# Kernel tuning notes

Measured on AMD Instinct MI355X. Metric: run time of the kernel, lower is better.

Reference implementation:

```python
"""One inference step of a hybrid streaming encoder (1 layer), serving two request groups with shared weights.

Layer (pre-norm, plain residual adds):
  h = RMSNorm(x)
  z = h @ w_in   (one combined input projection, columns partitioned into
                  [diff q | diff k | diff v | mla q-latent | mla kv-latent | mla rope key | gate_diff | gate_mla])
  branch A: differential attention (8 heads, two 64-d softmax maps per head, 128-d values, learned lambda,
            per-head RMSNorm * (1 - lambda_init)), T5 relative-position bias on both maps, chunk-causal mask
  branch B: multi-head latent attention (16 heads, q/kv low-rank latents, decoupled rotary key), chunk-causal mask
  each branch projected to D_MODEL, merged by per-channel sigmoid gates, then one output projection
  x = x + merged ; x = x + W_down relu(W_up RMSNorm(x))^2 ; final RMSNorm.
Chunk-causal: frame t reads every frame s with s // CHUNK <= t // CHUNK.

Inputs:
  x_prompt (BATCH, SEQ, D_MODEL)               first chunks of new streams, positions 0..SEQ-1
  x_sample (DEC_BATCH, DEC_SEQ, D_MODEL)       next frames of running streams, positions PAST_LEN..PAST_LEN+DEC_SEQ-1
  cache_diff_k   (DEPTH, DEC_BATCH, PAST_LEN, DIFF_HEADS, 2*DIFF_HEAD_DIM)   k1|k2 rows
  cache_diff_v   (DEPTH, DEC_BATCH, PAST_LEN, DIFF_HEADS, DIFF_V_DIM)
  cache_mla_ckv  (DEPTH, DEC_BATCH, PAST_LEN, MLA_KV_LORA)                   normalised kv latent
  cache_mla_krope(DEPTH, DEC_BATCH, PAST_LEN, MLA_ROPE_DIM)                  rotated decoupled key
  weights (per-layer arrays carry a leading DEPTH axis; rel_bias shared by all layers)

Output tuple:
  (y_prompt (BATCH, SEQ, D_MODEL), y_sample (DEC_BATCH, DEC_SEQ, D_MODEL),
   new_diff_k_prompt (DEPTH, BATCH, SEQ, DIFF_HEADS, 2*DIFF_HEAD_DIM),
   new_diff_v_prompt (DEPTH, BATCH, SEQ, DIFF_HEADS, DIFF_V_DIM),
   new_mla_ckv_prompt (DEPTH, BATCH, SEQ, MLA_KV_LORA),
   new_mla_krope_prompt (DEPTH, BATCH, SEQ, MLA_ROPE_DIM),
   new_diff_k_sample (DEPTH, DEC_BATCH, DEC_SEQ, DIFF_HEADS, 2*DIFF_HEAD_DIM),
   new_diff_v_sample (DEPTH, DEC_BATCH, DEC_SEQ, DIFF_HEADS, DIFF_V_DIM),
   new_mla_ckv_sample (DEPTH, DEC_BATCH, DEC_SEQ, MLA_KV_LORA),
   new_mla_krope_sample (DEPTH, DEC_BATCH, DEC_SEQ, MLA_ROPE_DIM))
"""
import math
import jax
import jax.numpy as jnp
from jax import lax

D_MODEL = 1024
BATCH = 32
SEQ = 2048
DEPTH = 1
DEC_BATCH = 8
DEC_SEQ = 16
PAST_LEN = 4096

CHUNK = 64
Q_BLOCK = 128
DIFF_HEADS = 8
DIFF_HEAD_DIM = 64
DIFF_V_DIM = 2 * DIFF_HEAD_DIM
MLA_HEADS = 16
MLA_NOPE_DIM = 64
MLA_ROPE_DIM = 32
MLA_V_DIM = 64
MLA_Q_LORA = 256
MLA_KV_LORA = 256
D_FF = 4 * D_MODEL
NUM_BUCKETS = 32
MAX_DISTANCE = 128
ROPE_THETA = 10000.0
EPS = 1e-6
NEG_INF = -1e30

DIFF_QK_W = DIFF_HEADS * 2 * DIFF_HEAD_DIM
DIFF_V_W = DIFF_HEADS * DIFF_V_DIM
IN_COLS = 2 * DIFF_QK_W + DIFF_V_W + MLA_Q_LORA + MLA_KV_LORA + MLA_ROPE_DIM + 2 * D_MODEL


def _in_splits():
    sizes = (DIFF_QK_W, DIFF_QK_W, DIFF_V_W, MLA_Q_LORA, MLA_KV_LORA, MLA_ROPE_DIM, D_MODEL, D_MODEL)
    out, acc = [], 0
    for s in sizes[:-1]:
        acc += s
        out.append(acc)
    return tuple(out)


def _rmsnorm(x, g):
    xf = x.astype(jnp.float32)
    y = xf * lax.rsqrt(jnp.mean(xf * xf, axis=-1, keepdims=True) + EPS) * g.astype(jnp.float32)
    return y.astype(x.dtype)


def _rope(x, pos):
    r = x.shape[-1]
    half = r // 2
    inv = jnp.power(ROPE_THETA, -jnp.arange(half, dtype=jnp.float32) * 2.0 / r)
    ang = pos.astype(jnp.float32)[:, None] * inv[None, :]
    ang = ang.reshape((ang.shape[0],) + (1,) * (x.ndim - 3) + (half,))
    cos, sin = jnp.cos(ang), jnp.sin(ang)
    xf = x.astype(jnp.float32)
    x1, x2 = xf[..., :half], xf[..., half:]
    return jnp.concatenate([x1 * cos - x2 * sin, x2 * cos + x1 * sin], axis=-1).astype(x.dtype)


def _t5_bias(q_pos, k_pos, table):
    rel = k_pos[None, :] - q_pos[:, None]
    half = NUM_BUCKETS // 2
    max_exact = half // 2
    n = jnp.abs(rel)
    nf = jnp.maximum(n, max_exact).astype(jnp.float32)
    large = max_exact + (jnp.log(nf / max_exact) / math.log(MAX_DISTANCE / max_exact)
                         * (half - max_exact)).astype(jnp.int32)
    large = jnp.minimum(large, half - 1)
    bucket = jnp.where(rel > 0, half, 0) + jnp.where(n < max_exact, n, large)
    return jnp.transpose(table[bucket].astype(jnp.float32), (2, 0, 1))


def _chunk_mask(q_pos, k_pos):
    return (k_pos // CHUNK)[None, :] <= (q_pos // CHUNK)[:, None]


def _sweep_queries(fn, qs, q_pos):
    t = q_pos.shape[0]
    if t <= Q_BLOCK:
        return fn(*qs, q_pos)
    nb = t // Q_BLOCK

    def to_blocks(a):
        return jnp.moveaxis(a.reshape((a.shape[0], nb, Q_BLOCK) + a.shape[2:]), 1, 0)

    out = lax.map(lambda args: fn(*args[0], args[1]),
                  (tuple(to_blocks(a) for a in qs), q_pos.reshape(nb, Q_BLOCK)))
    out = jnp.moveaxis(out, 0, 1)
    return out.reshape((out.shape[0], t) + out.shape[3:])


def _diff_attention(q, k_all, v_all, q_pos, k_pos, rel_bias, lam, subln, lambda_init):
    b, kl = k_all.shape[0], k_all.shape[1]
    k = k_all.reshape(b, kl, DIFF_HEADS, 2, DIFF_HEAD_DIM)
    scale = DIFF_HEAD_DIM ** -0.5

    def block(qb, qp):
        s = jnp.einsum('bqhnd,bkhnd->bnhqk', qb, k).astype(jnp.float32) * scale
        s = s + _t5_bias(qp, k_pos, rel_bias)[None, None]
        s = jnp.where(_chunk_mask(qp, k_pos)[None, None, None], s, NEG_INF)
        p = jax.nn.softmax(s, axis=-1)
        a = (p[:, 0] - lam * p[:, 1]).astype(v_all.dtype)
        return jnp.einsum('bhqk,bkhe->bqhe', a, v_all)

    o = _sweep_queries(block, (q,), q_pos)
    return _rmsnorm(o, subln) * (1.0 - lambda_init)


def _mla_attention(q_lat, q_rope, ckv_all, kr_all, q_pos, k_pos):
    scale = (MLA_NOPE_DIM + MLA_ROPE_DIM) ** -0.5

    def block(ql, qr, qp):
        s = (jnp.einsum('bqhc,bkc->bhqk', ql, ckv_all)
             + jnp.einsum('bqhr,bkr->bhqk', qr, kr_all)).astype(jnp.float32) * scale
        s = jnp.where(_chunk_mask(qp, k_pos)[None, None], s, NEG_INF)
        p = jax.nn.softmax(s, axis=-1).astype(ckv_all.dtype)
        return jnp.einsum('bhqk,bkc->bqhc', p, ckv_all)

    return _sweep_queries(block, (q_lat, q_rope), q_pos)


def _layer(x, q_pos, k_pos, past, layer_idx, rel_bias, norm_mix, w_in, lam_q1, lam_k1, lam_q2, lam_k2,
           diff_subln, mla_q_norm, mla_w_uq, mla_kv_norm, mla_w_uk, mla_w_uv, w_o_diff, w_o_mla, w_out,
           norm_mlp, w_up, w_down):
    b, t, _ = x.shape
    h = _rmsnorm(x, norm_mix)
    z = jnp.einsum('btd,dc->btc', h, w_in)
    q_d, k_d, v_d, c_q, c_kv, k_r, g_d, g_m = jnp.split(z, _in_splits(), axis=-1)

    k_new = k_d.reshape(b, t, DIFF_HEADS, 2 * DIFF_HEAD_DIM)
    v_new = v_d.reshape(b, t, DIFF_HEADS, DIFF_V_DIM)
    ckv_new = _rmsnorm(c_kv, mla_kv_norm)
    kr_new = _rope(k_r, q_pos)
    if past is None:
        k_all, v_all, ckv_all, kr_all = k_new, v_new, ckv_new, kr_new
    else:
        k_all = jnp.concatenate([past[0], k_new], axis=1)
        v_all = jnp.concatenate([past[1], v_new], axis=1)
        ckv_all = jnp.concatenate([past[2], ckv_new], axis=1)
        kr_all = jnp.concatenate([past[3], kr_new], axis=1)

    lambda_init = 0.8 - 0.6 * math.exp(-0.3 * layer_idx)
    lam = (jnp.exp(jnp.sum(lam_q1.astype(jnp.float32) * lam_k1.astype(jnp.float32)))
           - jnp.exp(jnp.sum(lam_q2.astype(jnp.float32) * lam_k2.astype(jnp.float32))) + lambda_init)
    q = q_d.reshape(b, t, DIFF_HEADS, 2, DIFF_HEAD_DIM)
    diff_out = _diff_attention(q, k_all, v_all, q_pos, k_pos, rel_bias, lam, diff_subln, lambda_init)

    cq = _rmsnorm(c_q, mla_q_norm)
    qm = jnp.einsum('btc,chd->bthd', cq, mla_w_uq)
    q_nope, q_rope = qm[..., :MLA_NOPE_DIM], _rope(qm[..., MLA_NOPE_DIM:], q_pos)
    q_lat = jnp.einsum('bthd,chd->bthc', q_nope, mla_w_uk)
    o_lat = _mla_attention(q_lat, q_rope, ckv_all, kr_all, q_pos, k_pos)
    mla_out = jnp.einsum('bthc,chd->bthd', o_lat, mla_w_uv)

    o_d = jnp.einsum('bthe,hed->btd', diff_out, w_o_diff)
    o_m = jnp.einsum('bthe,hed->btd', mla_out, w_o_mla)
    merged = jax.nn.sigmoid(g_d) * o_d + jax.nn.sigmoid(g_m) * o_m
    x = x + jnp.einsum('btd,de->bte', merged, w_out)

    u = jax.nn.relu(jnp.einsum('btd,df->btf', _rmsnorm(x, norm_mlp), w_up))
    x = x + jnp.einsum('btf,fd->btd', u * u, w_down)
    return x, (k_new, v_new, ckv_new, kr_new)


def setup_inputs(seed: int = 0) -> dict:
    key = jax.random.key(seed)
    ks = jax.random.split(key, 32)

    def nrm(k, shape, scale):
        return jax.random.normal(k, shape, dtype=jnp.float32) * scale

    def gain(k, shape):
        return 1.0 + nrm(k, shape, 0.05)

    L = DEPTH
    return {
        'x_prompt': nrm(ks[0], (BATCH, SEQ, D_MODEL), 1.0),
        'x_sample': nrm(ks[1], (DEC_BATCH, DEC_SEQ, D_MODEL), 1.0),
        'cache_diff_k': nrm(ks[2], (L, DEC_BATCH, PAST_LEN, DIFF_HEADS, 2 * DIFF_HEAD_DIM), 1.0),
        'cache_diff_v': nrm(ks[3], (L, DEC_BATCH, PAST_LEN, DIFF_HEADS, DIFF_V_DIM), 1.0),
        'cache_mla_ckv': nrm(ks[4], (L, DEC_BATCH, PAST_LEN, MLA_KV_LORA), 1.0),
        'cache_mla_krope': nrm(ks[5], (L, DEC_BATCH, PAST_LEN, MLA_ROPE_DIM), 1.0),
        'rel_bias': nrm(ks[6], (NUM_BUCKETS, DIFF_HEADS), 0.5),
        'norm_mix': gain(ks[7], (L, D_MODEL)),
        'w_in': nrm(ks[8], (L, D_MODEL, IN_COLS), D_MODEL ** -0.5),
        'lam_q1': nrm(ks[9], (L, DIFF_HEAD_DIM), 0.1),
        'lam_k1': nrm(ks[10], (L, DIFF_HEAD_DIM), 0.1),
        'lam_q2': nrm(ks[11], (L, DIFF_HEAD_DIM), 0.1),
        'lam_k2': nrm(ks[12], (L, DIFF_HEAD_DIM), 0.1),
        'diff_subln': gain(ks[13], (L, DIFF_V_DIM)),
        'mla_q_norm': gain(ks[14], (L, MLA_Q_LORA)),
        'mla_w_uq': nrm(ks[15], (L, MLA_Q_LORA, MLA_HEADS, MLA_NOPE_DIM + MLA_ROPE_DIM), MLA_Q_LORA ** -0.5),
        'mla_kv_norm': gain(ks[16], (L, MLA_KV_LORA)),
        'mla_w_uk': nrm(ks[17], (L, MLA_KV_LORA, MLA_HEADS, MLA_NOPE_DIM), MLA_KV_LORA ** -0.5),
        'mla_w_uv': nrm(ks[18], (L, MLA_KV_LORA, MLA_HEADS, MLA_V_DIM), MLA_KV_LORA ** -0.5),
        'w_o_diff': nrm(ks[19], (L, DIFF_HEADS, DIFF_V_DIM, D_MODEL), DIFF_V_W ** -0.5),
        'w_o_mla': nrm(ks[20], (L, MLA_HEADS, MLA_V_DIM, D_MODEL), (MLA_HEADS * MLA_V_DIM) ** -0.5),
        'w_out': nrm(ks[21], (L, D_MODEL, D_MODEL), D_MODEL ** -0.5),
        'norm_mlp': gain(ks[22], (L, D_MODEL)),
        'w_up': nrm(ks[23], (L, D_MODEL, D_FF), D_MODEL ** -0.5),
        'w_down': nrm(ks[24], (L, D_FF, D_MODEL), D_FF ** -0.5),
        'norm_final': gain(ks[25], (D_MODEL,)),
    }


def reference(x_prompt, x_sample, cache_diff_k, cache_diff_v, cache_mla_ckv, cache_mla_krope, rel_bias,
              norm_mix, w_in, lam_q1, lam_k1, lam_q2, lam_k2, diff_subln, mla_q_norm, mla_w_uq, mla_kv_norm,
              mla_w_uk, mla_w_uv, w_o_diff, w_o_mla, w_out, norm_mlp, w_up, w_down, norm_final):
    past_len = cache_diff_k.shape[2]
    pos_p = jnp.arange(x_prompt.shape[1], dtype=jnp.int32)
    pos_s = past_len + jnp.arange(x_sample.shape[1], dtype=jnp.int32)
    kpos_s = jnp.arange(past_len + x_sample.shape[1], dtype=jnp.int32)

    xp, xs = x_prompt, x_sample
    rows_p, rows_s = [], []
    for l in range(DEPTH):
        lw = (norm_mix[l], w_in[l], lam_q1[l], lam_k1[l], lam_q2[l], lam_k2[l], diff_subln[l], mla_q_norm[l],
              mla_w_uq[l], mla_kv_norm[l], mla_w_uk[l], mla_w_uv[l], w_o_diff[l], w_o_mla[l], w_out[l],
              norm_mlp[l], w_up[l], w_down[l])
        xp, rp = _layer(xp, pos_p, pos_p, None, l, rel_bias, *lw)
        past = (cache_diff_k[l], cache_diff_v[l], cache_mla_ckv[l], cache_mla_krope[l])
        xs, rs = _layer(xs, pos_s, kpos_s, past, l, rel_bias, *lw)
        rows_p.append(rp)
        rows_s.append(rs)

    y_prompt = _rmsnorm(xp, norm_final)
    y_sample = _rmsnorm(xs, norm_final)
    new_diff_k_prompt = jnp.stack([r[0] for r in rows_p])
    new_diff_v_prompt = jnp.stack([r[1] for r in rows_p])
    new_mla_ckv_prompt = jnp.stack([r[2] for r in rows_p])
    new_mla_krope_prompt = jnp.stack([r[3] for r in rows_p])
    new_diff_k_sample = jnp.stack([r[0] for r in rows_s])
    new_diff_v_sample = jnp.stack([r[1] for r in rows_s])
    new_mla_ckv_sample = jnp.stack([r[2] for r in rows_s])
    new_mla_krope_sample = jnp.stack([r[3] for r in rows_s])
    return (y_prompt, y_sample, new_diff_k_prompt, new_diff_v_prompt, new_mla_ckv_prompt, new_mla_krope_prompt,
            new_diff_k_sample, new_diff_v_sample, new_mla_ckv_sample, new_mla_krope_sample)
```

## Files before the change

### kernel.hip

```cpp
#include <hip/hip_runtime.h>
#include <hip/hip_cooperative_groups.h>
#include <cstdio>
#include <cstdint>
namespace cg = cooperative_groups;
namespace pg8 {
#define PG8_LAS __attribute__((address_space(3)))
typedef unsigned short bf16_t;
typedef short bf16x8 __attribute__((ext_vector_type(8)));
typedef float f32x4 __attribute__((ext_vector_type(4)));
typedef unsigned u32x4 __attribute__((ext_vector_type(4)));
constexpr int BM = 256, BK = 64, HALF = 128, HTB = HALF * BK * 2  , STAGE_BYTES = 8 * HTB, NXCD = 8, WGM = 8;

__host__ __device__ __forceinline__ int lds_byte(int r, int c) { const int st = (r >> 4) * 2 + (c >> 5), rr = r & 15, cc = c & 31, ob = rr * 64 + cc * 2; return st * 1024 + (ob ^ (((ob >> 9) & 1) << 5)); }
__host__ __device__ __forceinline__ void stage_rc(int b, int& R, int& C) { const int st = b / 1024, sb = b % 1024, swz = sb ^ (((sb >> 9) & 1) << 5); R = (st >> 1) * 16 + swz / 64; C = (st & 1) * 32 + (swz % 64) / 2; }
__host__ __device__ __forceinline__ int perm32(int rho) { const int n = rho >> 4, i = rho & 15; return 8 * (i >> 2) + 4 * n + (i & 3); }

struct Unit { int pm, pn; };
struct Gemm { const bf16_t* A; const bf16_t* Bt; int M, N, K; };

struct StaticOrder {
    int nM, nN, nwg, G, c;
    __host__ __device__ void init(int M, int N, int G_, int c_) { nM = M / BM; nN = N / BM; nwg = nM * nN; G = G_; c = c_; }
    __host__ __device__ bool next(int i, Unit& u) const {
        const long L = (long)i * G + c; if (L >= nwg) return false;
        int wgid = (int)L; { const int q = nwg / NXCD, r = nwg % NXCD, xcd = wgid % NXCD, off = wgid / NXCD; wgid = (xcd < r ? xcd * (q + 1) : r * (q + 1) + (xcd - r) * q) + off; }
        const int nig = WGM * nN, gid = wgid / nig, fm = gid * WGM, gsz = (nM - fm) < WGM ? (nM - fm) : WGM;
        u.pm = fm + ((wgid % nig) % gsz); u.pn = (wgid % nig) / gsz; return true;
    }
    __device__ __forceinline__ void a_ready(const Unit&) const {}
    __device__ __forceinline__ void done(const Unit&) const {}
};

__device__ __forceinline__ unsigned cvt_pk_bf16(float lo, float hi) { unsigned r; asm volatile("v_cvt_pk_bf16_f32 %0, %1, %2" : "=v"(r) : "v"(lo), "v"(hi)); return r; }
typedef float f32x2 __attribute__((ext_vector_type(2)));
template <class Epi, class Sched, bool ALIGN_EPI = false, bool SP2 = false>
__device__ __forceinline__ void gemm_phase(PG8_LAS unsigned char* lds, const Gemm g, const Sched& S, const Epi& E) {
    int tid_ = threadIdx.x; asm volatile("" : "+v"(tid_));
    const int tid = tid_, wid = __builtin_amdgcn_readfirstlane(tid >> 6), lane = tid & 63, wr = wid >> 2, wc = wid & 3, fr = lane & 15, fq = lane >> 4;
    const int K = g.K, nt = K / BK;
    unsigned voffA[2], voffB[2];
#pragma unroll
    for (int i = 0; i < 2; ++i) { int R, C; stage_rc(tid * 16 + i * 8192, R, C); const int Rb = Epi::PERM ? ((R & ~31) + perm32(R & 31)) : R;
        voffA[i] = (unsigned)(R * K + C) * 2u; voffB[i] = (unsigned)(Rb * K + C) * 2u; }
    const size_t kstep = (size_t)(BK * 2);
    const size_t hstep = (size_t)HALF * K * 2;
    const size_t tstep = 2 * hstep;
    const unsigned ldsw = (unsigned)wid * 1024u;
    const int aoff = lds_byte(wr * 64 + fr, fq * 8), boff = lds_byte(wc * 32 + fr, fq * 8);
#define PG8_SA(b, h) (((b) * 2 + (h)) * HTB)
#define PG8_SB(b, h) ((4 + (b) * 2 + (h)) * HTB)
#define PG8_STAGE(bufoff, gbase, voff) do { _Pragma("unroll") for (int _i = 0; _i < 2; ++_i) \
        __builtin_amdgcn_global_load_lds((const unsigned*)((const char*)(gbase) + (voff)[_i]), (PG8_LAS unsigned*)(lds + (bufoff) + ldsw + _i * 8192), 16, 0, 0); } while (0)
#define PG8_LDA(dst, b, h) do { _Pragma("unroll") for (int m = 0; m < 4; ++m) _Pragma("unroll") for (int k = 0; k < 2; ++k) dst[m][k] = *(const PG8_LAS bf16x8*)(lds + PG8_SA(b, h) + aoff + m * 2048 + k * 1024); } while (0)
#define PG8_LDB(dst, b, h) do { _Pragma("unroll") for (int n = 0; n < 2; ++n) _Pragma("unroll") for (int k = 0; k < 2; ++k) dst[n][k] = *(const PG8_LAS bf16x8*)(lds + PG8_SB(b, h) + boff + n * 2048 + k * 1024); } while (0)
#define PG8_MMA(ai, bj, At, Bt) do { __builtin_amdgcn_s_setprio(1); _Pragma("unroll") for (int m = 0; m < 4; ++m) _Pragma("unroll") for (int n = 0; n < 2; ++n) _Pragma("unroll") for (int k = 0; k < 2; ++k) \
        acc[ai][bj][m][n] = __builtin_amdgcn_mfma_f32_16x16x32_bf16(Bt[n][k], At[m][k], acc[ai][bj][m][n], 0, 0, 0); __builtin_amdgcn_s_setprio(0); } while (0)
#define PG8_WAIT_V(n) asm volatile("s_waitcnt vmcnt(" #n ")" ::: "memory")
#define PG8_WAIT_L(n) asm volatile("s_waitcnt lgkmcnt(" #n ")" ::: "memory")
#define PG8_BAR __builtin_amdgcn_s_barrier()
#define PG8_SCHED __builtin_amdgcn_sched_barrier(0)
    Unit cur, nxt; int ui = 0;
    if (!S.next(0, cur)) return;
    f32x4 acc[2][2][4][2];
#pragma unroll
    for (int a = 0; a < 2; ++a)
#pragma unroll
        for (int b = 0; b < 2; ++b)
#pragma unroll
            for (int m = 0; m < 4; ++m)
#pragma unroll
                for (int n = 0; n < 2; ++n) acc[a][b][m][n] = (f32x4){0.f, 0.f, 0.f, 0.f};
    bf16x8 At[4][2], B0[2][2], B1[2][2];
    const char* cA = (const char*)g.A + (size_t)cur.pm * tstep; const char* cB = (const char*)g.Bt + (size_t)cur.pn * tstep;
    S.a_ready(cur);
    if constexpr (SP2) {
        PG8_STAGE(PG8_SB(0, 0), cB, voffB); PG8_STAGE(PG8_SB(0, 1), cB + hstep, voffB); PG8_STAGE(PG8_SA(0, 0), cA, voffA); PG8_STAGE(PG8_SA(0, 1), cA + hstep, voffA);
        if (wr == 1) PG8_BAR;
        PG8_WAIT_V(2); PG8_BAR;
        PG8_STAGE(PG8_SB(1, 0), cB + kstep, voffB); PG8_STAGE(PG8_SA(1, 0), cA + kstep, voffA); PG8_STAGE(PG8_SB(1, 1), cB + hstep + kstep, voffB);
        PG8_WAIT_V(6); PG8_BAR;
    } else {
        PG8_STAGE(PG8_SB(0, 0), cB, voffB); PG8_STAGE(PG8_SA(0, 0), cA, voffA); PG8_STAGE(PG8_SB(0, 1), cB + hstep, voffB); PG8_STAGE(PG8_SA(0, 1), cA + hstep, voffA);
        if (wr == 1) PG8_BAR;
        PG8_WAIT_V(4); PG8_BAR;
        PG8_STAGE(PG8_SB(1, 0), cB + kstep, voffB); PG8_STAGE(PG8_SA(1, 0), cA + kstep, voffA); PG8_STAGE(PG8_SB(1, 1), cB + hstep + kstep, voffB);
        PG8_WAIT_V(6); PG8_BAR;
    }
    for (;;) {
        const bool has_next = S.next(ui + 1, nxt);
        const char* nA = has_next ? (const char*)g.A + (size_t)nxt.pm * tstep : cA; const char* nB = has_next ? (const char*)g.Bt + (size_t)nxt.pn * tstep : cB;
        for (int t = 0; t < nt; t += 2) {
            const bool last = (t == nt - 2);
            const char* a1 = cA + (size_t)(t + 1) * kstep;
            const char* a2 = last ? nA : cA + (size_t)(t + 2) * kstep; const char* b2 = last ? nB : cB + (size_t)(t + 2) * kstep;
            const char* a3 = a2 + kstep; const char* b3 = b2 + kstep;
            if (last && has_next) S.a_ready(nxt);
            if constexpr (SP2) {
            PG8_LDB(B0, 0, 0); PG8_LDB(B1, 0, 1); PG8_SCHED; PG8_LDA(At, 0, 0); PG8_STAGE(PG8_SA(1, 1), a1 + hstep, voffA);
            PG8_WAIT_V(8); PG8_WAIT_L(0); PG8_BAR; PG8_MMA(0, 0, At, B0); PG8_MMA(0, 1, At, B1); PG8_BAR; PG8_SCHED;
            PG8_LDA(At, 0, 1); PG8_STAGE(PG8_SB(0, 0), b2, voffB); PG8_STAGE(PG8_SB(0, 1), b2 + hstep, voffB); PG8_STAGE(PG8_SA(0, 0), a2, voffA);
            PG8_WAIT_V(8); PG8_WAIT_L(0); PG8_BAR; PG8_MMA(1, 0, At, B0); PG8_MMA(1, 1, At, B1); PG8_BAR; PG8_SCHED;
            PG8_LDB(B0, 1, 0); PG8_LDB(B1, 1, 1); PG8_SCHED; PG8_LDA(At, 1, 0); PG8_STAGE(PG8_SA(0, 1), a2 + hstep, voffA);
            PG8_WAIT_V(8); PG8_WAIT_L(0); PG8_BAR; PG8_MMA(0, 0, At, B0); PG8_MMA(0, 1, At, B1); PG8_BAR; PG8_SCHED;
            PG8_LDA(At, 1, 1); PG8_STAGE(PG8_SB(1, 0), b3, voffB); PG8_STAGE(PG8_SB(1, 1), b3 + hstep, voffB); PG8_STAGE(PG8_SA(1, 0), a3, voffA);
            PG8_WAIT_V(8); PG8_WAIT_L(0); PG8_BAR; PG8_MMA(1, 0, At, B0); PG8_MMA(1, 1, At, B1); PG8_BAR; PG8_SCHED;
            } else {
            PG8_LDB(B0, 0, 0); PG8_SCHED; PG8_LDA(At, 0, 0); PG8_STAGE(PG8_SA(1, 1), a1 + hstep, voffA);
            PG8_WAIT_L(8); PG8_BAR; PG8_WAIT_L(0); PG8_MMA(0, 0, At, B0); PG8_BAR; PG8_SCHED;
            PG8_LDB(B1, 0, 1); PG8_STAGE(PG8_SB(0, 0), b2, voffB);
            PG8_BAR; PG8_WAIT_L(0); PG8_MMA(0, 1, At, B1); PG8_BAR;
            PG8_LDA(At, 0, 1); PG8_STAGE(PG8_SA(0, 0), a2, voffA);
            PG8_BAR; PG8_WAIT_L(0); PG8_MMA(1, 0, At, B0); PG8_BAR; PG8_SCHED;
            PG8_STAGE(PG8_SB(0, 1), b2 + hstep, voffB);
            PG8_WAIT_V(6); PG8_BAR; PG8_MMA(1, 1, At, B1); PG8_BAR;
            PG8_LDB(B0, 1, 0); PG8_SCHED; PG8_LDA(At, 1, 0); PG8_STAGE(PG8_SA(0, 1), a2 + hstep, voffA);
            PG8_WAIT_L(8); PG8_BAR; PG8_WAIT_L(0); PG8_MMA(0, 0, At, B0); PG8_BAR; PG8_SCHED;
            PG8_LDB(B1, 1, 1); PG8_STAGE(PG8_SB(1, 0), b3, voffB);
            PG8_BAR; PG8_WAIT_L(0); PG8_MMA(0, 1, At, B1); PG8_BAR;
            PG8_LDA(At, 1, 1); PG8_STAGE(PG8_SA(1, 0), a3, voffA);
            PG8_BAR; PG8_WAIT_L(0); PG8_MMA(1, 0, At, B0); PG8_BAR; PG8_SCHED;
            PG8_STAGE(PG8_SB(1, 1), b3 + hstep, voffB);
            PG8_WAIT_V(6); PG8_BAR; PG8_MMA(1, 1, At, B1); PG8_BAR;
            }
        }
        if constexpr (ALIGN_EPI) { if (wr == 0) PG8_BAR; }
        if constexpr (!Epi::AFTER_DRAIN) { E(acc, cur, wr, wc, fr, fq); S.done(cur); }
        if (!has_next) break;
#pragma unroll
        for (int a = 0; a < 2; ++a)
#pragma unroll
            for (int b = 0; b < 2; ++b)
#pragma unroll
                for (int m = 0; m < 4; ++m)
#pragma unroll
                    for (int n = 0; n < 2; ++n) acc[a][b][m][n] = (f32x4){0.f, 0.f, 0.f, 0.f};
        cur = nxt; cA = nA; cB = nB; ++ui;
        if constexpr (ALIGN_EPI) { if (wr == 1) PG8_BAR; }
    }
    PG8_WAIT_V(0);
    if constexpr (!ALIGN_EPI) { if (wr == 0) PG8_BAR; }
    PG8_BAR;
    if constexpr (Epi::AFTER_DRAIN) { E.fused(acc, cur, wr, wc, fr, fq, lds, wid, lane); S.done(cur); }
#undef PG8_SA
#undef PG8_SB
#undef PG8_STAGE
#undef PG8_LDA
#undef PG8_LDB
#undef PG8_MMA
#undef PG8_WAIT_V
#undef PG8_WAIT_L
#undef PG8_BAR
#undef PG8_SCHED
}
}

#define LAS __attribute__((address_space(3)))
typedef unsigned short bf16;
typedef float f32x4 __attribute__((ext_vector_type(4)));
typedef float f32x2 __attribute__((ext_vector_type(2)));
typedef float f32x16 __attribute__((ext_vector_type(16)));
typedef short bf16x8 __attribute__((ext_vector_type(8)));
typedef short s16x4 __attribute__((ext_vector_type(4)));
typedef unsigned u32x4 __attribute__((ext_vector_type(4)));
typedef unsigned u32x2 __attribute__((ext_vector_type(2)));

constexpr int DM = 1024, NB = 32, TS = 2048, SB = 8, ST = 16, PAST = 4096;
constexpr int NPG = 2;
constexpr int RG = NB * TS / NPG;
constexpr int GBATCH = NB / NPG;
constexpr int NGRP = NPG + 1;
constexpr int NIN = 5888;
constexpr float LOG2E = 1.4426950408889634f;
constexpr float EPSN = 1e-6f;
constexpr int NSPLIT = 4;
constexpr int CACHE_ROWS = SB * PAST;

constexpr size_t O_YP = 0, O_YS = 67108864, O_KDP = 67239936, O_VDP = 134348800, O_CKVP = 201457664, O_KRP = 218234880,
                 O_KDS = 220332032, O_VDS = 220463104, O_CKVS = 220594176, O_KRS = 220626944;
constexpr size_t MiB = 1u << 20;
constexpr size_t WS_TAB = 0;
constexpr size_t WS_ROPE = 8192;
constexpr size_t WS_WIN = 1 * MiB;
constexpr size_t WS_WUQ = WS_WIN + (size_t)NIN * 1024 * 2;
constexpr size_t WS_WUKV = WS_WUQ + 1536 * 256 * 2;
constexpr size_t WS_WOD = WS_WUKV + 2048 * 256 * 2;
constexpr size_t WS_WOM = WS_WOD + 2 * MiB;
constexpr size_t WS_WOUT = WS_WOM + 2 * MiB;
constexpr size_t WS_WUP = WS_WOUT + 2 * MiB;
constexpr size_t WS_WDN = WS_WUP + 8 * MiB;
constexpr size_t WS_WEND = WS_WDN + 8 * MiB;
constexpr size_t WS_SAMP = 37 * MiB;
constexpr size_t WS_PART = 44 * MiB;
constexpr size_t WS_PO_D = WS_PART, WS_PO_M = WS_PART + 8 * MiB, WS_PM = WS_PART + 12 * MiB, WS_PL = WS_PM + 131072;
constexpr size_t WS_PROMPT = 58 * MiB;
constexpr size_t GRP_BYTES_PER_ROW = 27712;
constexpr size_t WS_NEED = WS_PROMPT + (size_t)RG * GRP_BYTES_PER_ROW;
static_assert(WS_WEND <= WS_SAMP && WS_SAMP + 256 * GRP_BYTES_PER_ROW <= WS_PART && WS_PL + 131072 <= WS_PROMPT, "ws map");
constexpr size_t C_KDC = 0, C_VDC = 64 * MiB, C_KNC = 128 * MiB, C_VMC = 192 * MiB, C_CKVC = 256 * MiB, C_KRC = 272 * MiB;

struct Args { const float* in[26]; float* out; unsigned char* ws; int pad0, pad1; };

struct Grp {
    const float* x; float* y; float* okd; float* ovd; float* ockv; float* okr;
    int nvalid, ntiles, sample;
    bf16 *QD, *KD, *VD, *QN, *U, *XN, *QR, *KN, *VM, *GD, *GM, *DO, *MO, *CQ, *CKV, *KR; float* ZS;
};
__device__ __forceinline__ Grp make_grp(const Args& a, int g) {
    Grp G; unsigned char* base; size_t RC;
    if (g == 0) {
        G.x = a.in[1]; G.y = a.out + O_YS; G.okd = a.out + O_KDS; G.ovd = a.out + O_VDS; G.ockv = a.out + O_CKVS; G.okr = a.out + O_KRS;
        G.nvalid = SB * ST; G.ntiles = 1; G.sample = 1; base = a.ws + WS_SAMP; RC = 256;
    } else {
        const size_t r0 = (size_t)(g - 1) * RG;
        G.x = a.in[0] + r0 * 1024; G.y = a.out + O_YP + r0 * 1024; G.okd = a.out + O_KDP + r0 * 1024; G.ovd = a.out + O_VDP + r0 * 1024;
        G.ockv = a.out + O_CKVP + r0 * 256; G.okr = a.out + O_KRP + r0 * 32;
        G.nvalid = RG; G.ntiles = RG / 256; G.sample = 0; base = a.ws + WS_PROMPT; RC = RG;
    }
    G.QD = (bf16*)(base); G.KD = (bf16*)(base + RC * 2048); G.VD = (bf16*)(base + RC * 4096); G.QN = (bf16*)(base + RC * 6144); G.U = (bf16*)base;
    G.XN = (bf16*)(base + RC * 8192); G.QR = (bf16*)(base + RC * 10240); G.KN = (bf16*)(base + RC * 11264); G.VM = (bf16*)(base + RC * 13312);
    G.GD = (bf16*)(base + RC * 15360); G.GM = (bf16*)(base + RC * 17408); G.DO = (bf16*)(base + RC * 19456); G.MO = (bf16*)(base + RC * 21504);
    G.ZS = (float*)(base + RC * 23552); G.CQ = (bf16*)(base + RC * 26624); G.CKV = (bf16*)(base + RC * 27136); G.KR = (bf16*)(base + RC * 27648);
    return G;
}

template <int M> __device__ __forceinline__ float swz_xor(float v) { return __int_as_float(__builtin_amdgcn_ds_swizzle(__float_as_int(v), 0x1F | (M << 10))); }
__device__ __forceinline__ float half_sum32(float v) { v += swz_xor<1>(v); v += swz_xor<2>(v); v += swz_xor<4>(v); v += swz_xor<8>(v); v += swz_xor<16>(v); return v; }
__device__ __forceinline__ float wave_sum(float v) {
    v = half_sum32(v);
    auto rr = __builtin_amdgcn_permlane32_swap(__float_as_uint(v), __float_as_uint(v), false, false);
    return __uint_as_float(rr[0]) + __uint_as_float(rr[1]);
}
__device__ __forceinline__ unsigned f2bf(float f) { unsigned u = __builtin_bit_cast(unsigned, f); return (u + 0x7fffu + ((u >> 16) & 1u)) >> 16; }
__device__ __forceinline__ unsigned pk2(float lo, float hi) { return f2bf(lo) | (f2bf(hi) << 16); }
__device__ __forceinline__ float bflo(unsigned w) { return __builtin_bit_cast(float, w << 16); }
__device__ __forceinline__ float bfhi(unsigned w) { return __builtin_bit_cast(float, w & 0xffff0000u); }
__device__ __forceinline__ void st_bf4(bf16* p, f32x4 v) { u32x2 w; w.x = pk2(v[0], v[1]); w.y = pk2(v[2], v[3]); *(u32x2*)p = w; }
__device__ __forceinline__ f32x4 ld_bf4(const bf16* p) { const u32x2 w = *(const u32x2*)p; return (f32x4){bflo(w.x), bfhi(w.x), bflo(w.y), bfhi(w.y)}; }
__device__ __forceinline__ float sigm(float x) { return 1.f / (1.f + __expf(-x)); }

#define EPI_LOOP(BODY) \
    _Pragma("unroll") for (int ai = 0; ai < 2; ++ai) _Pragma("unroll") for (int m = 0; m < 4; ++m) { const int row = u.pm * 256 + ai * 128 + wr * 64 + m * 16 + fr; const size_t rw = (size_t)row; (void)rw; \
    _Pragma("unroll") for (int bj = 0; bj < 2; ++bj) _Pragma("unroll") for (int n = 0; n < 2; ++n) { const int cl = bj * 128 + wc * 32 + n * 16 + 4 * fq; const f32x4 v = acc[ai][bj][m][n]; BODY } }

typedef const f32x4 (&AccRef)[2][2][4][2];

struct EpiIn {
    static constexpr bool PERM = false, AFTER_DRAIN = false;
    bf16 *QD, *KD, *VD, *GD, *GM; float *ZS, *okd, *ovd; int nvalid; float qs;
    __device__ __forceinline__ void operator()(AccRef acc, const pg8::Unit& u, int wr, int wc, int fr, int fq) const {
        const int t = u.pn;
        if (t < 4) { const int c0 = t * 256; EPI_LOOP( st_bf4(QD + rw * 1024 + c0 + cl, v * qs); ) }
        else if (t < 8) { const int c0 = (t - 4) * 256; EPI_LOOP( st_bf4(KD + rw * 1024 + c0 + cl, v); if (row < nvalid) *(f32x4*)(okd + rw * 1024 + c0 + cl) = v; ) }
        else if (t < 12) { const int c0 = (t - 8) * 256; EPI_LOOP( st_bf4(VD + rw * 1024 + c0 + cl, v); if (row < nvalid) *(f32x4*)(ovd + rw * 1024 + c0 + cl) = v; ) }
        else if (t < 15) { const int c0 = (t - 12) * 256; EPI_LOOP( *(f32x4*)(ZS + rw * 768 + c0 + cl) = v; ) }
        else if (t < 19) { const int c0 = (t - 15) * 256; EPI_LOOP( st_bf4(GD + rw * 1024 + c0 + cl, ((f32x4){sigm(v[0]), sigm(v[1]), sigm(v[2]), sigm(v[3])})); ) }
        else { const int c0 = (t - 19) * 256; EPI_LOOP( st_bf4(GM + rw * 1024 + c0 + cl, ((f32x4){sigm(v[0]), sigm(v[1]), sigm(v[2]), sigm(v[3])})); ) }
    }
};
struct EpiQ {
    static constexpr bool PERM = false, AFTER_DRAIN = false;
    bf16 *QN, *QR; const float* rope; int sample; float qs;
    __device__ __forceinline__ void operator()(AccRef acc, const pg8::Unit& u, int wr, int wc, int fr, int fq) const {
        const int t = u.pn;
        if (t < 4) { const int c0 = t * 256; EPI_LOOP( st_bf4(QN + rw * 1024 + c0 + cl, v * qs); ) }
        else {
            const int c0 = (t - 4) * 256;
#pragma unroll
            for (int ai = 0; ai < 2; ++ai)
#pragma unroll
                for (int m = 0; m < 4; ++m) {
                    const int row = u.pm * 256 + ai * 128 + wr * 64 + m * 16 + fr;
                    const int pos = sample ? (PAST + (row & (ST - 1))) : (row & (TS - 1));
                    const f32x4 cs0 = *(const f32x4*)(rope + (size_t)pos * 32 + 8 * fq), cs1 = *(const f32x4*)(rope + (size_t)pos * 32 + 8 * fq + 4);
#pragma unroll
                    for (int bj = 0; bj < 2; ++bj) {
                        const f32x4 x1 = acc[ai][bj][m][0], x2 = acc[ai][bj][m][1];
                        f32x4 o1, o2;
                        o1[0] = x1[0] * cs0[0] - x2[0] * cs0[1]; o2[0] = x2[0] * cs0[0] + x1[0] * cs0[1];
                        o1[1] = x1[1] * cs0[2] - x2[1] * cs0[3]; o2[1] = x2[1] * cs0[2] + x1[1] * cs0[3];
                        o1[2] = x1[2] * cs1[0] - x2[2] * cs1[1]; o2[2] = x2[2] * cs1[0] + x1[2] * cs1[1];
                        o1[3] = x1[3] * cs1[2] - x2[3] * cs1[3]; o2[3] = x2[3] * cs1[2] + x1[3] * cs1[3];
                        bf16* p = QR + (size_t)row * 512 + c0 + bj * 128 + wc * 32 + 4 * fq;
                        st_bf4(p, o1 * qs); st_bf4(p + 16, o2 * qs);
                    }
                }
        }
    }
};
struct EpiKV {
    static constexpr bool PERM = false, AFTER_DRAIN = false;
    bf16 *KN, *VM;
    __device__ __forceinline__ void operator()(AccRef acc, const pg8::Unit& u, int wr, int wc, int fr, int fq) const {
        const int t = u.pn; bf16* O = t < 4 ? KN : VM; const int c0 = (t & 3) * 256;
        EPI_LOOP( st_bf4(O + rw * 1024 + c0 + cl, v); )
    }
};
struct EpiM1 {
    static constexpr bool PERM = false, AFTER_DRAIN = false;
    const bf16* Gt; bf16* MG;
    __device__ __forceinline__ void operator()(AccRef acc, const pg8::Unit& u, int wr, int wc, int fr, int fq) const {
        const int c0 = u.pn * 256;
        EPI_LOOP( const f32x4 g = ld_bf4(Gt + rw * 1024 + c0 + cl); st_bf4(MG + rw * 1024 + c0 + cl, g * v); )
    }
};
struct EpiM2 {
    static constexpr bool PERM = false, AFTER_DRAIN = false;
    const bf16* Gt; bf16* MG;
    __device__ __forceinline__ void operator()(AccRef acc, const pg8::Unit& u, int wr, int wc, int fr, int fq) const {
        const int c0 = u.pn * 256;
        EPI_LOOP( const f32x4 g = ld_bf4(Gt + rw * 1024 + c0 + cl); const f32x4 o = ld_bf4(MG + rw * 1024 + c0 + cl); st_bf4(MG + rw * 1024 + c0 + cl, o + g * v); )
    }
};
struct EpiOut {
    static constexpr bool PERM = false, AFTER_DRAIN = false;
    const float* x; float* y; int nvalid;
    __device__ __forceinline__ void operator()(AccRef acc, const pg8::Unit& u, int wr, int wc, int fr, int fq) const {
        const int c0 = u.pn * 256;
        EPI_LOOP( if (row < nvalid) { const f32x4 b = *(const f32x4*)(x + rw * 1024 + c0 + cl); *(f32x4*)(y + rw * 1024 + c0 + cl) = b + v; } )
    }
};
struct EpiUp {
    static constexpr bool PERM = false, AFTER_DRAIN = false;
    bf16* U;
    __device__ __forceinline__ void operator()(AccRef acc, const pg8::Unit& u, int wr, int wc, int fr, int fq) const {
        const int c0 = u.pn * 256;
        EPI_LOOP( f32x4 r; r[0] = fmaxf(v[0], 0.f); r[1] = fmaxf(v[1], 0.f); r[2] = fmaxf(v[2], 0.f); r[3] = fmaxf(v[3], 0.f); st_bf4(U + rw * 4096 + c0 + cl, r * r); )
    }
};
struct EpiDown {
    static constexpr bool PERM = false, AFTER_DRAIN = false;
    float* y; int nvalid;
    __device__ __forceinline__ void operator()(AccRef acc, const pg8::Unit& u, int wr, int wc, int fr, int fq) const {
        const int c0 = u.pn * 256;
        EPI_LOOP( if (row < nvalid) { float* p = y + rw * 1024 + c0 + cl; *(f32x4*)p = *(const f32x4*)p + v; } )
    }
};

template <class Epi>
__device__ __forceinline__ void run_gemm(LAS unsigned char* lds, const bf16* A, const bf16* Bt, int M, int N, int K, const Epi& E) {
    pg8::Gemm g{A, Bt, M, N, K}; pg8::StaticOrder S; S.init(M, N, (int)gridDim.x, (int)blockIdx.x);
    pg8::gemm_phase<Epi, pg8::StaticOrder, true, true>(lds, g, S, E);
}

__device__ __forceinline__ void rms_rows_bf16(const float* src, bf16* dst, const float* gain, int nvalid, int ntotal, int gw, int ngw, int lane) {
    for (int r = gw; r < ntotal; r += ngw) {
        u32x2* o8 = (u32x2*)(dst + (size_t)r * 1024) + lane;
        if (r >= nvalid) {
#pragma unroll
            for (int j = 0; j < 4; ++j) o8[64 * j] = (u32x2){0u, 0u};
            continue;
        }
        const f32x4* xr = (const f32x4*)(src + (size_t)r * 1024) + lane;
        f32x4 v[4]; float s = 0.f;
#pragma unroll
        for (int j = 0; j < 4; ++j) { v[j] = xr[64 * j]; s += (v[j][0] * v[j][0] + v[j][1] * v[j][1]) + (v[j][2] * v[j][2] + v[j][3] * v[j][3]); }
        const float rs = 1.0f / sqrtf(wave_sum(s) * (1.f / 1024.f) + EPSN);
#pragma unroll
        for (int j = 0; j < 4; ++j) { const f32x4 g = ((const f32x4*)gain)[lane + 64 * j]; const f32x4 o = v[j] * rs * g; o8[64 * j] = (u32x2){pk2(o[0], o[1]), pk2(o[2], o[3])}; }
    }
}
__device__ __forceinline__ void rms_rows_f32_inplace(float* y, const float* gain, int nvalid, int gw, int ngw, int lane) {
    for (int r = gw; r < nvalid; r += ngw) {
        f32x4* xr = (f32x4*)(y + (size_t)r * 1024) + lane;
        f32x4 v[4]; float s = 0.f;
#pragma unroll
        for (int j = 0; j < 4; ++j) { v[j] = xr[64 * j]; s += (v[j][0] * v[j][0] + v[j][1] * v[j][1]) + (v[j][2] * v[j][2] + v[j][3] * v[j][3]); }
        const float rs = 1.0f / sqrtf(wave_sum(s) * (1.f / 1024.f) + EPSN);
#pragma unroll
        for (int j = 0; j < 4; ++j) { const f32x4 g = ((const f32x4*)gain)[lane + 64 * j]; xr[64 * j] = v[j] * rs * g; }
    }
}
__device__ __forceinline__ void phase_small(const Grp& G, const float* gq, const float* gkv, const float* rope, int gw, int ngw, int lane) {
    const int ntotal = G.ntiles * 256;
    for (int r = gw; r < ntotal; r += ngw) {
        const float* z = G.ZS + (size_t)r * 768;
        const f32x4 cq = ((const f32x4*)z)[lane], ck = ((const f32x4*)(z + 256))[lane];
        const float s1 = wave_sum((cq[0] * cq[0] + cq[1] * cq[1]) + (cq[2] * cq[2] + cq[3] * cq[3]));
        const float s2 = wave_sum((ck[0] * ck[0] + ck[1] * ck[1]) + (ck[2] * ck[2] + ck[3] * ck[3]));
        const float r1 = 1.0f / sqrtf(s1 * (1.f / 256.f) + EPSN), r2 = 1.0f / sqrtf(s2 * (1.f / 256.f) + EPSN);
        const f32x4 o1 = cq * r1 * ((const f32x4*)gq)[lane], o2 = ck * r2 * ((const f32x4*)gkv)[lane];
        ((u32x2*)(G.CQ + (size_t)r * 256))[lane] = (u32x2){pk2(o1[0], o1[1]), pk2(o1[2], o1[3])};
        ((u32x2*)(G.CKV + (size_t)r * 256))[lane] = (u32x2){pk2(o2[0], o2[1]), pk2(o2[2], o2[3])};
        if (r < G.nvalid) ((f32x4*)(G.ockv + (size_t)r * 256))[lane] = o2;
        if (lane < 16) {
            const int pos = G.sample ? (PAST + (r & (ST - 1))) : (r & (TS - 1));
            const float x1 = z[512 + lane], x2 = z[512 + 16 + lane];
            const f32x2 cs = *(const f32x2*)(rope + (size_t)pos * 32 + 2 * lane);
            const float a = x1 * cs[0] - x2 * cs[1], b = x2 * cs[0] + x1 * cs[1];
            G.KR[(size_t)r * 32 + lane] = (bf16)f2bf(a); G.KR[(size_t)r * 32 + 16 + lane] = (bf16)f2bf(b);
            if (r < G.nvalid) { G.okr[(size_t)r * 32 + lane] = a; G.okr[(size_t)r * 32 + 16 + lane] = b; }
        }
    }
}

__device__ __forceinline__ void tr_item(const float* W, int K, int N, bf16* WT, int k0, int n0, int drow0, LAS float* scr, int lane) {
#pragma unroll 8
    for (int i = 0; i < 32; ++i) { const int kk = 2 * i + (lane >> 5); scr[kk * 33 + (lane & 31)] = W[(size_t)(k0 + kk) * N + n0 + (lane & 31)]; }
    asm volatile("s_waitcnt lgkmcnt(0)" ::: "memory");
    const int c = lane & 7;
#pragma unroll
    for (int j = 0; j < 4; ++j) { const int n = (lane >> 3) + 8 * j; const LAS float* s = scr + (8 * c) * 33 + n;
        u32x4 o; o.x = pk2(s[0 * 33], s[1 * 33]); o.y = pk2(s[2 * 33], s[3 * 33]); o.z = pk2(s[4 * 33], s[5 * 33]); o.w = pk2(s[6 * 33], s[7 * 33]);
        *(u32x4*)(WT + (size_t)(drow0 + n) * K + k0 + 8 * c) = o; }
    asm volatile("s_waitcnt lgkmcnt(0)" ::: "memory");
}
__device__ __forceinline__ int map_in(int n0) {
    if (n0 < 3616) return n0;
    if (n0 < 4640) return n0 - 3616 + 3840;
    return n0 - 4640 + 4864;
}
__device__ __forceinline__ int map_uq(int n0) { const int hh = n0 / 96, d0 = n0 % 96; return d0 < 64 ? hh * 64 + d0 : 1024 + hh * 32 + (d0 - 64); }
__device__ __forceinline__ void cvt8(const float* src, bf16* dst, size_t n8, size_t gt, size_t ngt) {
    for (size_t i = gt; i < n8; i += ngt) { const f32x4 a = ((const f32x4*)src)[2 * i], b = ((const f32x4*)src)[2 * i + 1];
        ((u32x4*)dst)[i] = (u32x4){pk2(a[0], a[1]), pk2(a[2], a[3]), pk2(b[0], b[1]), pk2(b[2], b[3])}; }
}
__device__ __forceinline__ void phase_prologue(const Args& a, LAS unsigned char* lds, int gw, int ngw, int lane, int wave) {
    unsigned char* ws = a.ws;
    LAS float* scr = (LAS float*)(lds + wave * 16384);
    constexpr int I_IN = 16 * 177, I_UQ = 4 * 48, I_UK = 4 * 32, I_UV = 4 * 32, I_O = 16 * 32, I_UP = 16 * 128, I_DN = 64 * 32;
    constexpr int NITEMS = I_IN + I_UQ + I_UK + I_UV + 3 * I_O + I_UP + I_DN;
    for (int it = gw; it < NITEMS; it += ngw) {
        int r = it;
        if (r < I_IN) { const int kb = r / 177, nb = r % 177; tr_item(a.in[8], 1024, 5664, (bf16*)(ws + WS_WIN), 64 * kb, 32 * nb, map_in(32 * nb), scr, lane); continue; } r -= I_IN;
        if (r < I_UQ) { const int kb = r / 48, nb = r % 48; tr_item(a.in[15], 256, 1536, (bf16*)(ws + WS_WUQ), 64 * kb, 32 * nb, map_uq(32 * nb), scr, lane); continue; } r -= I_UQ;
        if (r < I_UK) { const int kb = r / 32, nb = r % 32; tr_item(a.in[17], 256, 1024, (bf16*)(ws + WS_WUKV), 64 * kb, 32 * nb, 32 * nb, scr, lane); continue; } r -= I_UK;
        if (r < I_UV) { const int kb = r / 32, nb = r % 32; tr_item(a.in[18], 256, 1024, (bf16*)(ws + WS_WUKV), 64 * kb, 32 * nb, 1024 + 32 * nb, scr, lane); continue; } r -= I_UV;
        if (r < I_O) { const int kb = r / 32, nb = r % 32; tr_item(a.in[19], 1024, 1024, (bf16*)(ws + WS_WOD), 64 * kb, 32 * nb, 32 * nb, scr, lane); continue; } r -= I_O;
        if (r < I_O) { const int kb = r / 32, nb = r % 32; tr_item(a.in[20], 1024, 1024, (bf16*)(ws + WS_WOM), 64 * kb, 32 * nb, 32 * nb, scr, lane); continue; } r -= I_O;
        if (r < I_O) { const int kb = r / 32, nb = r % 32; tr_item(a.in[21], 1024, 1024, (bf16*)(ws + WS_WOUT), 64 * kb, 32 * nb, 32 * nb, scr, lane); continue; } r -= I_O;
        if (r < I_UP) { const int kb = r / 128, nb = r % 128; tr_item(a.in[23], 1024, 4096, (bf16*)(ws + WS_WUP), 64 * kb, 32 * nb, 32 * nb, scr, lane); continue; } r -= I_UP;
        { const int kb = r / 32, nb = r % 32; tr_item(a.in[24], 4096, 1024, (bf16*)(ws + WS_WDN), 64 * kb, 32 * nb, 32 * nb, scr, lane); }
    }
    const size_t gt = (size_t)gw * 64 + lane, ngt = (size_t)ngw * 64;
    { u32x4* z = (u32x4*)(ws + WS_WIN + (size_t)3616 * 2048); for (size_t i = gt; i < (size_t)224 * 128; i += ngt) z[i] = (u32x4){0u, 0u, 0u, 0u}; }
    unsigned char* cb = ws + WS_PROMPT;
    cvt8(a.in[2], (bf16*)(cb + C_KDC), (size_t)CACHE_ROWS * 128, gt, ngt);
    cvt8(a.in[3], (bf16*)(cb + C_VDC), (size_t)CACHE_ROWS * 128, gt, ngt);
    cvt8(a.in[4], (bf16*)(cb + C_CKVC), (size_t)CACHE_ROWS * 32, gt, ngt);
    cvt8(a.in[5], (bf16*)(cb + C_KRC), (size_t)CACHE_ROWS * 4, gt, ngt);
    float* tab = (float*)(ws + WS_TAB);
    for (size_t i = gt; i < 8 * 192; i += ngt) {
        const int h = (int)i / 192, idx = (int)i % 192, rel = idx - 128, n = rel < 0 ? -rel : rel;
        int bucket = n;
        if (n >= 8) { int j = (31 - __clz(n * n)) - 6; bucket = 8 + j; if (bucket > 15) bucket = 15; }
        if (rel > 0) bucket += 16;
        tab[i] = a.in[6][bucket * 8 + h] * LOG2E;
    }
    if (gt == 0) {
        float d1 = 0.f, d2 = 0.f;
        for (int i = 0; i < 64; ++i) { d1 += a.in[9][i] * a.in[10][i]; d2 += a.in[11][i] * a.in[12][i]; }
        tab[1536] = expf(d1) - expf(d2) + 0.2f;
    }
    float* rope = (float*)(ws + WS_ROPE);
    for (size_t i = gt; i < (size_t)(PAST + ST) * 16; i += ngt) {
        const int pos = (int)(i >> 4), k = (int)(i & 15);
        const float inv = __builtin_amdgcn_exp2f(-(float)k * 0.8304820237218406f);
        const float ang = (float)pos * inv;
        const double rev = (double)ang * 0.15915494309189535;
        const float fr = (float)(rev - __builtin_rint(rev));
        rope[2 * i] = __builtin_amdgcn_cosf(fr); rope[2 * i + 1] = __builtin_amdgcn_sinf(fr);
    }
}

#ifndef ATTMASK
#define ATTMASK 15
#endif
constexpr int AL_TAB = 0, AL_WSF = 6144, AL_TILE = 8192;

__device__ __forceinline__ int crow(int r, int hi) { return (r & 3) + 8 * (r >> 2) + 4 * hi; }
__device__ __forceinline__ float xmax32(float v) { auto rr = __builtin_amdgcn_permlane32_swap(__float_as_uint(v), __float_as_uint(v), false, false); return fmaxf(__uint_as_float(rr[0]), __uint_as_float(rr[1])); }
__device__ __forceinline__ float xsum32(float v) { auto rr = __builtin_amdgcn_permlane32_swap(__float_as_uint(v), __float_as_uint(v), false, false); return __uint_as_float(rr[0]) + __uint_as_float(rr[1]); }
typedef __bf16 bf16x2_t __attribute__((ext_vector_type(2)));
__device__ __forceinline__ unsigned cvtpk(float lo, float hi) { f32x2 v = {lo, hi}; bf16x2_t b = __builtin_convertvector(v, bf16x2_t); return __builtin_bit_cast(unsigned, b); }
__device__ __forceinline__ bf16x8 pack8(float a0, float a1, float a2, float a3, float a4, float a5, float a6, float a7) {
    u32x4 w = {cvtpk(a0, a1), cvtpk(a2, a3), cvtpk(a4, a5), cvtpk(a6, a7)}; return __builtin_bit_cast(bf16x8, w);
}
typedef short v4i16_t __attribute__((ext_vector_type(4)));
__device__ __forceinline__ s16x4 vtr(const LAS unsigned char* p) { return __builtin_bit_cast(s16x4, __builtin_amdgcn_ds_read_tr16_b64_v4i16((LAS v4i16_t*)p)); }

template <int DQK, int DV> struct AttnState { bf16x8 qf[DQK / 16]; f32x16 o[DV / 32]; float m, l; };

template <int DQK, int DV, bool HAS_BIAS>
__device__ __forceinline__ void attn_tile(AttnState<DQK, DV>& st, const LAS unsigned char* Kt, const LAS unsigned char* Vt, int bias_mode, float cbias, const LAS float* tab, int rel0, int nkeys, LAS float* wsf, int lane) {
    constexpr int PK = DQK * 2 + 16, PV = DV * 2 + 64, KS = DQK / 16, NDB = DV / 32;
    const int q = lane & 31, hi = lane >> 5;
    f32x16 p0, p1;
    if (HAS_BIAS && bias_mode == 2) {
#pragma unroll
        for (int r = 0; r < 16; ++r) {
            const int k = crow(r, hi);
            const int i0 = min(max(rel0 + k + 128, 0), 191), i1 = min(max(rel0 + k + 160, 0), 191);
            p0[r] = tab[i0]; p1[r] = tab[i1];
        }
    } else {
        const float ini = (HAS_BIAS && bias_mode == 1) ? cbias : 0.f;
#pragma unroll
        for (int r = 0; r < 16; ++r) { p0[r] = ini; p1[r] = ini; }
    }
    const LAS unsigned char* kp = Kt + q * PK + hi * 16;
#pragma unroll
    for (int ks = 0; ks < KS; ++ks) {
        const bf16x8 a0 = *(const LAS bf16x8*)(kp + ks * 32);
        const bf16x8 a1 = *(const LAS bf16x8*)(kp + 32 * PK + ks * 32);
        p0 = __builtin_amdgcn_mfma_f32_32x32x16_bf16(a0, st.qf[ks], p0, 0, 0, 0);
        p1 = __builtin_amdgcn_mfma_f32_32x32x16_bf16(a1, st.qf[ks], p1, 0, 0, 0);
    }
    __builtin_amdgcn_sched_barrier(0);
    if (nkeys < 64) {
#pragma unroll
        for (int r = 0; r < 16; ++r) { const int k = crow(r, hi); if (k >= nkeys) p0[r] = -1e30f; if (k + 32 >= nkeys) p1[r] = -1e30f; }
    }
    float mx = fmaxf(p0[0], p1[0]);
#pragma unroll
    for (int r = 1; r < 16; ++r) mx = fmaxf(mx, fmaxf(p0[r], p1[r]));
    mx = xmax32(mx);
    const float mnew = fmaxf(st.m, mx);
    if (__any(mnew > st.m)) {
        const float f = __builtin_amdgcn_exp2f(st.m - mnew);
        st.l *= f; st.m = mnew;
        if (hi == 0) wsf[q] = f;
#pragma unroll
        for (int r = 0; r < 16; ++r) { const float fr = wsf[crow(r, hi)];
#pragma unroll
            for (int db = 0; db < NDB; ++db) st.o[db][r] *= fr; }
    }
    float sum = 0.f;
#pragma unroll
    for (int r = 0; r < 16; ++r) { p0[r] = __builtin_amdgcn_exp2f(p0[r] - st.m); p1[r] = __builtin_amdgcn_exp2f(p1[r] - st.m); sum += p0[r] + p1[r]; }
    st.l += sum;
    bf16x8 pf[4];
    pf[0] = pack8(p0[0], p0[1], p0[2], p0[3], p0[4], p0[5], p0[6], p0[7]);
    pf[1] = pack8(p0[8], p0[9], p0[10], p0[11], p0[12], p0[13], p0[14], p0[15]);
    pf[2] = pack8(p1[0], p1[1], p1[2], p1[3], p1[4], p1[5], p1[6], p1[7]);
    pf[3] = pack8(p1[8], p1[9], p1[10], p1[11], p1[12], p1[13], p1[14], p1[15]);
    __builtin_amdgcn_sched_barrier(0);
    const int q4 = (lane & 15) >> 2, blk = (lane >> 4) & 1, pp = lane & 3;
    const LAS unsigned char* vp = Vt + (4 * hi + q4) * PV + (16 * blk + 4 * pp) * 2;
#pragma unroll
    for (int db = 0; db < NDB; ++db) {
#pragma unroll
        for (int s4 = 0; s4 < 4; ++s4) {
            const s16x4 lo = vtr(vp + (16 * s4) * PV + db * 64), h4 = vtr(vp + (16 * s4 + 8) * PV + db * 64);
            const bf16x8 vb = {lo[0], lo[1], lo[2], lo[3], h4[0], h4[1], h4[2], h4[3]};
            st.o[db] = __builtin_amdgcn_mfma_f32_32x32x16_bf16(pf[s4], vb, st.o[db], 0, 0, 0);
        }
        if (NDB > 2 && (db & 1)) __builtin_amdgcn_sched_barrier(0);
    }
}

template <int DQK, int DV>
__device__ __forceinline__ void attn_init(AttnState<DQK, DV>& st) {
    st.m = -1e30f; st.l = 0.f;
#pragma unroll
    for (int db = 0; db < DV / 32; ++db)
#pragma unroll
        for (int r = 0; r < 16; ++r) st.o[db][r] = 0.f;
}

template <bool DIFF>
__device__ __forceinline__ void attn_unit_coop(const Grp& G, int b, int h, int qb, LAS unsigned char* lds, float lam, const float* subln) {
    constexpr int DQK = DIFF ? 64 : 96, DV = DIFF ? 128 : 64, PK = DQK * 2 + 16, PV = DV * 2 + 64, KB = 64 * PK, VB = 64 * PV, TB = KB + VB, NDB = DV / 32;
    int tid_ = threadIdx.x; asm volatile("" : "+v"(tid_));
    const int tid = tid_, lane = tid & 63, wid = __builtin_amdgcn_readfirstlane(tid >> 6), q = lane & 31, hi = lane >> 5;
    const size_t seq0 = (size_t)b * TS;
    const int qrow0 = qb * 256 + wid * 32;
    const int NT = 4 * qb + 4, my_nt = 4 * qb + (wid >> 1) + 1;
    const LAS float* tab = (const LAS float*)(lds + AL_TAB) + h * 192;
    LAS float* wsf = (LAS float*)(lds + AL_WSF) + wid * 64;
    LAS unsigned char* tiles = lds + AL_TILE;
    const float cbias = DIFF ? tab[0] : 0.f;
#pragma unroll 1
    for (int n = 0; n < (DIFF ? 2 : 1); ++n) {
        AttnState<DQK, DV> st; attn_init(st);
        if (DIFF) { const bf16* qp = G.QD + (seq0 + qrow0 + q) * 1024 + h * 128 + n * 64 + hi * 8;
#pragma unroll
            for (int ks = 0; ks < 4; ++ks) st.qf[ks] = *(const bf16x8*)(qp + ks * 16);
        } else { const bf16* qn = G.QN + (seq0 + qrow0 + q) * 1024 + h * 64 + hi * 8; const bf16* qr = G.QR + (seq0 + qrow0 + q) * 512 + h * 32 + hi * 8;
#pragma unroll
            for (int ks = 0; ks < 4; ++ks) st.qf[ks] = *(const bf16x8*)(qn + ks * 16);
#pragma unroll
            for (int ks = 0; ks < 2; ++ks) st.qf[4 + ks] = *(const bf16x8*)(qr + ks * 16);
        }
        const bf16* ksrc = (DIFF ? G.KD + h * 128 + n * 64 : G.KN + h * 64) + (seq0 + (tid >> 3)) * 1024 + (tid & 7) * 8;
        const int kdst = (tid >> 3) * PK + (tid & 7) * 16;
        const bf16* k2src = G.KR + (seq0 + ((tid & 255) >> 2)) * 32 + (tid & 3) * 8;
        const int k2dst = ((tid & 255) >> 2) * PK + 128 + (tid & 3) * 16;
        const bf16* vsrc = DIFF ? G.VD + (seq0 + (tid >> 4)) * 1024 + h * 128 + (tid & 15) * 8 : G.VM + (seq0 + (tid >> 3)) * 1024 + h * 64 + (tid & 7) * 8;
        const int vdst = DIFF ? KB + (tid >> 4) * PV + (tid & 15) * 16 : KB + (tid >> 3) * PV + (tid & 7) * 16;
        u32x4 rk, rk2 = {0u, 0u, 0u, 0u}, rv0, rv1 = {0u, 0u, 0u, 0u};
#define ATT_LOAD(j) do { rk = *(const u32x4*)(ksrc + (size_t)(j) * 64 * 1024); if (!DIFF && tid < 256) rk2 = *(const u32x4*)(k2src + (size_t)(j) * 64 * 32); \
        rv0 = *(const u32x4*)(vsrc + (size_t)(j) * 64 * 1024); if (DIFF) rv1 = *(const u32x4*)(vsrc + (size_t)(j) * 64 * 1024 + 32 * 1024); } while (0)
#define ATT_STORE(bufp) do { *(LAS u32x4*)((bufp) + kdst) = rk; if (!DIFF && tid < 256) *(LAS u32x4*)((bufp) + k2dst) = rk2; \
        *(LAS u32x4*)((bufp) + vdst) = rv0; if (DIFF) *(LAS u32x4*)((bufp) + vdst + 32 * PV) = rv1; } while (0)
        ATT_LOAD(0); ATT_STORE(tiles);
        __syncthreads();
        for (int j = 0; j < NT; ++j) {
            LAS unsigned char* cur = tiles + (j & 1) * TB; LAS unsigned char* nxt = tiles + ((j + 1) & 1) * TB;
            if (j + 1 < NT) ATT_LOAD(j + 1);
            if (j < my_nt) {
                const int kb = 64 * j;
                const int mode = DIFF ? ((kb + 63 - qrow0 <= -128) ? 1 : 2) : 0;
                attn_tile<DQK, DV, DIFF>(st, cur, cur + KB, mode, cbias, tab, kb - (qrow0 + q), 64, wsf, lane);
            }
            if (j + 1 < NT) ATT_STORE(nxt);
            __syncthreads();
        }
#undef ATT_LOAD
#undef ATT_STORE
        const float lt = xsum32(st.l);
        if (hi == 0) wsf[32 + q] = lt;
        float inv[16];
#pragma unroll
        for (int r = 0; r < 16; ++r) inv[r] = 1.0f / wsf[32 + crow(r, hi)];
        bf16* obase = (DIFF ? (n == 0 ? G.DO : G.XN) + h * 128 : G.MO + h * 64) + (seq0 + qrow0) * 1024 + q;
#pragma unroll
        for (int db = 0; db < NDB; ++db)
#pragma unroll
            for (int r = 0; r < 16; ++r) obase[(size_t)crow(r, hi) * 1024 + db * 32] = (bf16)f2bf(st.o[db][r] * inv[r]);
    }
}

__device__ __forceinline__ void phase_diffmix(const Grp& G, float lam, const float* subln, int gw, int ngw, int lane) {
    const int c = (lane & 7) * 16;
    float g[16];
#pragma unroll
    for (int i = 0; i < 16; ++i) g[i] = subln[c + i] * 0.8f;
    for (int r = gw; r < G.nvalid; r += ngw) {
        bf16* p1 = G.DO + (size_t)r * 1024 + lane * 16; const bf16* p2 = G.XN + (size_t)r * 1024 + lane * 16;
        const u32x4 a0 = ((const u32x4*)p1)[0], a1 = ((const u32x4*)p1)[1], b0 = ((const u32x4*)p2)[0], b1 = ((const u32x4*)p2)[1];
        float v[16];
#pragma unroll
        for (int i = 0; i < 4; ++i) { v[2 * i] = bflo(a0[i]) - lam * bflo(b0[i]); v[2 * i + 1] = bfhi(a0[i]) - lam * bfhi(b0[i]);
                                      v[8 + 2 * i] = bflo(a1[i]) - lam * bflo(b1[i]); v[8 + 2 * i + 1] = bfhi(a1[i]) - lam * bfhi(b1[i]); }
        float s = 0.f;
#pragma unroll
        for (int i = 0; i < 16; ++i) s += v[i] * v[i];
        s += swz_xor<1>(s); s += swz_xor<2>(s); s += swz_xor<4>(s);
        const float rs = 1.0f / sqrtf(s * (1.f / 128.f) + EPSN);
        u32x4 o0, o1;
#pragma unroll
        for (int i = 0; i < 4; ++i) { o0[i] = pk2(v[2 * i] * rs * g[2 * i], v[2 * i + 1] * rs * g[2 * i + 1]); o1[i] = pk2(v[8 + 2 * i] * rs * g[8 + 2 * i], v[8 + 2 * i + 1] * rs * g[8 + 2 * i + 1]); }
        ((u32x4*)p1)[0] = o0; ((u32x4*)p1)[1] = o1;
    }
}

template <bool DIFF>
__device__ __forceinline__ void attn_unit_wave(const Grp& G, const unsigned char* cb, int b, int h, int n, int j0, int j1, int wu, float* PO, float* PM, float* PL,
                                               LAS unsigned char* wt, LAS float* wsf, const LAS float* tab0, int lane_in) {
    int lane = lane_in; asm volatile("" : "+v"(lane));
    constexpr int DQK = DIFF ? 64 : 96, DV = DIFF ? 128 : 64, PK = DQK * 2 + 16, PV = DV * 2 + 64, KB = 64 * PK, NDB = DV / 32;
    const int q = lane & 31, hi = lane >> 5;
    const LAS float* tab = tab0 + h * 192;
    const float cbias = DIFF ? tab[0] : 0.f;
    AttnState<DQK, DV> st; attn_init(st);
    const size_t qrow = (size_t)b * ST + q;
    if (DIFF) { const bf16* qp = G.QD + qrow * 1024 + h * 128 + n * 64 + hi * 8;
#pragma unroll
        for (int ks = 0; ks < 4; ++ks) st.qf[ks] = *(const bf16x8*)(qp + ks * 16);
    } else { const bf16* qn = G.QN + qrow * 1024 + h * 64 + hi * 8; const bf16* qr = G.QR + qrow * 512 + h * 32 + hi * 8;
#pragma unroll
        for (int ks = 0; ks < 4; ++ks) st.qf[ks] = *(const bf16x8*)(qn + ks * 16);
#pragma unroll
        for (int ks = 0; ks < 2; ++ks) st.qf[4 + ks] = *(const bf16x8*)(qr + ks * 16);
    }
    for (int j = j0; j < j1; ++j) {
        const bf16 *kA, *kB2, *vA; int nkeys;
        if (j < 64) { const size_t r0 = (size_t)b * PAST + 64 * j; nkeys = 64;
            kA = DIFF ? (const bf16*)(cb + C_KDC) + r0 * 1024 + h * 128 + n * 64 : (const bf16*)(cb + C_KNC) + r0 * 1024 + h * 64;
            kB2 = (const bf16*)(cb + C_KRC) + r0 * 32;
            vA = DIFF ? (const bf16*)(cb + C_VDC) + r0 * 1024 + h * 128 : (const bf16*)(cb + C_VMC) + r0 * 1024 + h * 64;
        } else { const size_t r0 = (size_t)b * ST; nkeys = ST;
            kA = DIFF ? G.KD + r0 * 1024 + h * 128 + n * 64 : G.KN + r0 * 1024 + h * 64;
            kB2 = G.KR + r0 * 32;
            vA = DIFF ? G.VD + r0 * 1024 + h * 128 : G.VM + r0 * 1024 + h * 64;
        }
        { u32x4 t[8];
#pragma unroll
            for (int i = 0; i < 8; ++i) { const int idx = lane + 64 * i; t[i] = *(const u32x4*)(kA + (size_t)(idx >> 3) * 1024 + (idx & 7) * 8); }
#pragma unroll
            for (int i = 0; i < 8; ++i) { const int idx = lane + 64 * i; *(LAS u32x4*)(wt + (idx >> 3) * PK + (idx & 7) * 16) = t[i]; } }
        if (!DIFF) { u32x4 t[4];
#pragma unroll
            for (int i = 0; i < 4; ++i) { const int idx = lane + 64 * i; t[i] = *(const u32x4*)(kB2 + (size_t)(idx >> 2) * 32 + (idx & 3) * 8); }
#pragma unroll
            for (int i = 0; i < 4; ++i) { const int idx = lane + 64 * i; *(LAS u32x4*)(wt + (idx >> 2) * PK + 128 + (idx & 3) * 16) = t[i]; } }
        if (DIFF) {
#pragma unroll
            for (int hf = 0; hf < 2; ++hf) { u32x4 t[8];
#pragma unroll
                for (int i = 0; i < 8; ++i) { const int idx = lane + 64 * i + 512 * hf; t[i] = *(const u32x4*)(vA + (size_t)(idx >> 4) * 1024 + (idx & 15) * 8); }
#pragma unroll
                for (int i = 0; i < 8; ++i) { const int idx = lane + 64 * i + 512 * hf; *(LAS u32x4*)(wt + KB + (idx >> 4) * PV + (idx & 15) * 16) = t[i]; } }
        } else { u32x4 t[8];
#pragma unroll
            for (int i = 0; i < 8; ++i) { const int idx = lane + 64 * i; t[i] = *(const u32x4*)(vA + (size_t)(idx >> 3) * 1024 + (idx & 7) * 8); }
#pragma unroll
            for (int i = 0; i < 8; ++i) { const int idx = lane + 64 * i; *(LAS u32x4*)(wt + KB + (idx >> 3) * PV + (idx & 7) * 16) = t[i]; } }
        const int kb = 64 * j;
        const int mode = DIFF ? ((j <= 61) ? 1 : 2) : 0;
        attn_tile<DQK, DV, DIFF>(st, wt, wt + KB, mode, cbias, tab, kb - (PAST + q), nkeys, wsf, lane);
    }
    const float lt = xsum32(st.l);
    if (hi == 0) { PM[wu * 32 + q] = st.m; PL[wu * 32 + q] = lt; }
#pragma unroll
    for (int db = 0; db < NDB; ++db)
#pragma unroll
        for (int r = 0; r < 16; ++r) PO[((size_t)wu * 32 + crow(r, hi)) * DV + db * 32 + q] = st.o[db][r];
}

__device__ __forceinline__ void phase_combine(const Grp& G, const float* POd, const float* POm, const float* PM, const float* PL, float lam, const float* subln, int gw, int ngw, int lane) {
    for (int it = gw; it < SB * 8 * ST + SB * 16 * ST; it += ngw) {
        if (it < SB * 8 * ST) {
            const int qq = it & 15, h = (it >> 4) & 7, b = it >> 7;
            float val[2] = {0.f, 0.f};
#pragma unroll
            for (int n = 0; n < 2; ++n) {
                const int wu0 = ((b * 8 + h) * 2 + n) * NSPLIT;
                float M = -1e30f;
#pragma unroll
                for (int s = 0; s < NSPLIT; ++s) M = fmaxf(M, PM[(wu0 + s) * 32 + qq]);
                float L = 0.f, a0 = 0.f, a1 = 0.f;
#pragma unroll
                for (int s = 0; s < NSPLIT; ++s) { const float w = __builtin_amdgcn_exp2f(PM[(wu0 + s) * 32 + qq] - M); L += PL[(wu0 + s) * 32 + qq] * w;
                    const float* po = POd + ((size_t)(wu0 + s) * 32 + qq) * 128; a0 += po[lane] * w; a1 += po[lane + 64] * w; }
                const float sc = (n == 0 ? 1.f : -lam) / L;
                val[0] += a0 * sc; val[1] += a1 * sc;
            }
            const float ss = wave_sum(val[0] * val[0] + val[1] * val[1]);
            const float rs = 0.8f / sqrtf(ss * (1.f / 128.f) + EPSN);
            bf16* o = G.DO + (size_t)(b * ST + qq) * 1024 + h * 128;
            o[lane] = (bf16)f2bf(val[0] * rs * subln[lane]); o[lane + 64] = (bf16)f2bf(val[1] * rs * subln[lane + 64]);
        } else {
            const int i2 = it - SB * 8 * ST; const int qq = i2 & 15, h = (i2 >> 4) & 15, b = i2 >> 8;
            const int wu0 = 512 + (b * 16 + h) * NSPLIT;
            float M = -1e30f;
#pragma unroll
            for (int s = 0; s < NSPLIT; ++s) M = fmaxf(M, PM[(wu0 + s) * 32 + qq]);
            float L = 0.f, a0 = 0.f;
#pragma unroll
            for (int s = 0; s < NSPLIT; ++s) { const float w = __builtin_amdgcn_exp2f(PM[(wu0 + s) * 32 + qq] - M); L += PL[(wu0 + s) * 32 + qq] * w;
                a0 += POm[((size_t)(wu0 - 512 + s) * 32 + qq) * 64 + lane] * w; }
            G.MO[(size_t)(b * ST + qq) * 1024 + h * 64 + lane] = (bf16)f2bf(a0 / L);
        }
    }
}

__device__ __forceinline__ void phase_attention(const Args& a, const Grp& G, LAS unsigned char* lds) {
    int tid_ = threadIdx.x; asm volatile("" : "+v"(tid_));
    const int tid = tid_, lane = tid & 63, wid = __builtin_amdgcn_readfirstlane(tid >> 6);
    const float* tabg = (const float*)(a.ws + WS_TAB);
    for (int i = tid; i < 8 * 192; i += 512) ((LAS float*)(lds + AL_TAB))[i] = tabg[i];
    const float lam = tabg[1536];
    const float* subln = a.in[13];
    __syncthreads();
    if (G.sample) {
        if (wid < 4) {
            constexpr int TBD = 64 * (64 * 2 + 16) + 64 * (128 * 2 + 64);
            LAS unsigned char* wt = lds + AL_TILE + wid * TBD;
            LAS float* wsf = (LAS float*)(lds + AL_WSF) + wid * 64;
            const LAS float* tab0 = (const LAS float*)(lds + AL_TAB);
            const unsigned char* cb = a.ws + WS_PROMPT;
            for (int wu = (int)blockIdx.x * 4 + wid; wu < 1024; wu += (int)gridDim.x * 4) {
                const int s = wu & 3; const int j0 = s == 0 ? 0 : 17 + 16 * (s - 1), j1 = 17 + 16 * s;
                if (wu < 512) {
#if ATTMASK & 1
 const int n = (wu >> 2) & 1, h = (wu >> 3) & 7, b = wu >> 6;
                    attn_unit_wave<true>(G, cb, b, h, n, j0, j1, wu, (float*)(a.ws + WS_PO_D), (float*)(a.ws + WS_PM), (float*)(a.ws + WS_PL), wt, wsf, tab0, lane);
#endif
                } else {
#if ATTMASK & 2
 const int i2 = wu - 512; const int h = (i2 >> 2) & 15, b = i2 >> 6;
                    attn_unit_wave<false>(G, cb, b, h, 0, j0, j1, wu, (float*)(a.ws + WS_PO_M) - (size_t)512 * 32 * 64, (float*)(a.ws + WS_PM), (float*)(a.ws + WS_PL), wt, wsf, tab0, lane);
#endif
                }
            }
        }
    } else {
        for (int v = (int)blockIdx.x; v < 256; v += (int)gridDim.x) {
            { const int bh = v >> 1, b = bh >> 3, h = bh & 7, par = v & 1;
                for (int i = 0; i < 4; ++i) { const int qb = par ? ((i == 0) ? 6 : (i == 1) ? 1 : (i == 2) ? 4 : 3) : ((i == 0) ? 7 : (i == 1) ? 0 : (i == 2) ? 5 : 2);

#if ATTMASK & 4
                    attn_unit_coop<true>(G, b, h, qb, lds, lam, subln);
#endif
 } }
            { const int b = v >> 4, h = v & 15;

#if ATTMASK & 8
                for (int qb = 7; qb >= 0; --qb) attn_unit_coop<false>(G, b, h, qb, lds, lam, subln);
#endif
 }
        }
    }
}

constexpr int LDS_BYTES = 147456;
#ifndef PHMASK
#define PHMASK 0xffff
#endif

#define XB_TMO      128
#define XB_XCNT(j)  (256  + 64 * (j))
#define XB_XSUB(j)  (1280 + 64 * (j))
#define XB_XGEN(j)  (2304 + 64 * (j))
#define XB_TOP      3328
#define XB_TOPGEN   3392
#define XCD_BAR_WORDS 3456
#define XB_SPIN_CAP (1u << 18)

__device__ __forceinline__ unsigned xb_ld(unsigned* p)              { return __hip_atomic_load(p, __ATOMIC_RELAXED, __HIP_MEMORY_SCOPE_AGENT); }
__device__ __forceinline__ unsigned xb_add(unsigned* p, unsigned v) { return __hip_atomic_fetch_add(p, v, __ATOMIC_RELAXED, __HIP_MEMORY_SCOPE_AGENT); }
__device__ __forceinline__ unsigned xb_xcc_id() { return (unsigned)__builtin_amdgcn_s_getreg((3 << 11) | 20) & 0xFu; }
#define XB_SPIN(cond, bar) do { unsigned _sp = 0; while (cond) { __builtin_amdgcn_s_sleep(1); \
    if ((++_sp & 255u) == 0u) { if (xb_ld(&(bar)[XB_TMO])) break; if (_sp > XB_SPIN_CAP) { atomicAdd(&(bar)[XB_TMO], 1u); break; } } } } while (0)

struct XcdBarrier {
    unsigned* bar; unsigned x;
    volatile LAS unsigned* st;
};

__device__ __forceinline__ XcdBarrier xcd_barrier_post(unsigned* bar, volatile LAS unsigned* st) {
    XcdBarrier b; b.bar = bar; b.x = xb_xcc_id(); b.st = st;
    if (threadIdx.x == 0) (void)xb_add(&bar[XB_XCNT(b.x)], 1u);
    return b;
}
__device__ __forceinline__ void xcd_barrier_complete(unsigned* bar, unsigned x, unsigned& nloc, unsigned& nx) {
    const unsigned G = gridDim.x * gridDim.y * gridDim.z;
    unsigned sum, cnt, mine, sp = 0u;
    for (;;) {
        sum = 0u; cnt = 0u; mine = 0u;
#pragma unroll
        for (unsigned j = 0; j < 16; ++j) { const unsigned c = xb_ld(&bar[XB_XCNT(j)]); sum += c; cnt += (c > 0u) ? 1u : 0u; mine = (j == x) ? c : mine; }
        if (sum == G) break;
        __builtin_amdgcn_s_sleep(1);
        if ((++sp & 255u) == 0u) { if (xb_ld(&bar[XB_TMO])) break; if (sp > XB_SPIN_CAP) { atomicAdd(&bar[XB_TMO], 1u); break; } }
    }
    nloc = mine > 0u ? mine : 1u; nx = cnt > 0u ? cnt : 1u;
}

__device__ __forceinline__ void xcd_barrier(const XcdBarrier& b) {
    asm volatile("s_waitcnt vmcnt(0)" ::: "memory");
    __syncthreads();
    if (threadIdx.x == 0) {
        unsigned* bar = b.bar;
        __builtin_amdgcn_s_waitcnt(0);
        unsigned nloc = b.st[0], nx = b.st[1];
        if (nloc == 0u) { xcd_barrier_complete(bar, b.x, nloc, nx); b.st[0] = nloc; b.st[1] = nx; }
        const unsigned old = xb_add(&bar[XB_XSUB(b.x)], 1u);
        const unsigned gen = old / nloc;
        if (old + 1u == (gen + 1u) * nloc) {
            __builtin_amdgcn_fence(__ATOMIC_RELEASE, "agent");
            asm volatile("s_waitcnt vmcnt(0)" ::: "memory");
            const unsigned og = xb_add(&bar[XB_TOP], 1u);
            const unsigned tg = og / nx;
            if (og + 1u == (tg + 1u) * nx) xb_add(&bar[XB_TOPGEN], 1u);
            else XB_SPIN(xb_ld(&bar[XB_TOPGEN]) == tg, bar);
            __builtin_amdgcn_fence(__ATOMIC_ACQUIRE, "agent");
            xb_add(&bar[XB_XGEN(b.x)], 1u);
            asm volatile("s_waitcnt vmcnt(0)" ::: "memory");
        } else {
            XB_SPIN(xb_ld(&bar[XB_XGEN(b.x)]) == gen, bar);
            __builtin_amdgcn_fence(__ATOMIC_ACQUIRE, "agent");
            asm volatile("s_waitcnt vmcnt(0)" ::: "memory");
        }
    }
    __syncthreads();
}

constexpr size_t WS_BAR = 786432;
constexpr int LDS_BARST = 131072 + 512;
constexpr int LDS_PTAB = 131072;
__device__ __forceinline__ const void* lds_ptr(LAS const unsigned long long* pt, int i) {
    const unsigned long long v = pt[i];
    const unsigned lo = __builtin_amdgcn_readfirstlane((unsigned)v), hi = __builtin_amdgcn_readfirstlane((unsigned)(v >> 32));
    return (const void*)(const __attribute__((address_space(1))) void*)(((unsigned long long)hi << 32) | lo);
}
__device__ __forceinline__ Args load_args(LAS unsigned char* lds) {
    int z = 0; asm volatile("" : "+s"(z));
    LAS const unsigned long long* pt = (LAS const unsigned long long*)(lds + LDS_PTAB + z);
    Args a;
#pragma unroll
    for (int i = 0; i < 26; ++i) a.in[i] = (const float*)lds_ptr(pt, i);
    a.out = (float*)lds_ptr(pt, 26); a.ws = (unsigned char*)lds_ptr(pt, 27); a.pad0 = 0; a.pad1 = 0;
    return a;
}
__global__ void __launch_bounds__(512, 2) fwd_megakernel(Args ka) {
    extern __shared__ __attribute__((aligned(16))) unsigned char lds_raw[];
    LAS unsigned char* lds = (LAS unsigned char*)lds_raw;
    cg::grid_group grid = cg::this_grid();
    if (threadIdx.x == 0) {
        LAS unsigned long long* pt = (LAS unsigned long long*)(lds + LDS_PTAB);
#pragma unroll
        for (int i = 0; i < 26; ++i) pt[i] = (unsigned long long)ka.in[i];
        pt[26] = (unsigned long long)ka.out; pt[27] = (unsigned long long)ka.ws;
    }
    if (threadIdx.x == 0) { ((LAS unsigned*)(lds + LDS_BARST))[0] = 0u; ((LAS unsigned*)(lds + LDS_BARST))[1] = 0u; }
    __syncthreads();
    (void)xcd_barrier_post((unsigned*)(ka.ws + WS_BAR), (volatile LAS unsigned*)(lds + LDS_BARST));
#if PHMASK & 1
    { const int tid = threadIdx.x, lane = tid & 63, wave = __builtin_amdgcn_readfirstlane(tid >> 6); const Args a = load_args(lds);
      phase_prologue(a, lds, (int)blockIdx.x * 8 + wave, (int)gridDim.x * 8, lane, wave); }
#endif
    grid.sync();

#define GBAR() do { int z_ = 0; asm volatile("" : "+s"(z_)); XcdBarrier b_; b_.bar = (unsigned*)((unsigned char*)lds_ptr((LAS const unsigned long long*)(lds + LDS_PTAB + z_), 27) + WS_BAR); \
    b_.x = xb_xcc_id(); b_.st = (volatile LAS unsigned*)(lds + LDS_BARST + z_); xcd_barrier(b_); } while (0)
#define PH_BEGIN int tid_ = threadIdx.x, g_ = g; asm volatile("" : "+v"(tid_), "+s"(g_)); const int lane = tid_ & 63, wave = __builtin_amdgcn_readfirstlane(tid_ >> 6); \
    const int gw = (int)blockIdx.x * 8 + wave, ngw = (int)gridDim.x * 8; const Args a = load_args(lds); unsigned char* ws = a.ws; const float* rope = (const float*)(ws + WS_ROPE); (void)rope; const Grp G = make_grp(a, g_); const int M = G.ntiles * 256; (void)lane; (void)gw; (void)ngw; (void)M;
#pragma unroll 1
    for (int g = 0; g < NGRP; ++g) {
        { PH_BEGIN rms_rows_bf16(G.x, G.XN, a.in[7], G.nvalid, M, gw, ngw, lane); }
        GBAR();
#if PHMASK & 2
        { PH_BEGIN EpiIn E{G.QD, G.KD, G.VD, G.GD, G.GM, G.ZS, G.okd, G.ovd, G.nvalid, 0.125f * LOG2E};
          run_gemm(lds, G.XN, (const bf16*)(ws + WS_WIN), M, NIN, 1024, E); }
#endif
        GBAR();
        { PH_BEGIN phase_small(G, a.in[14], a.in[16], rope, gw, ngw, lane); }
        GBAR();
#if PHMASK & 4
        { PH_BEGIN EpiQ E{G.QN, G.QR, rope, G.sample, 0.10206207261596575f * LOG2E};
          run_gemm(lds, G.CQ, (const bf16*)(ws + WS_WUQ), M, 1536, 256, E); }
#endif
#if PHMASK & 8
        { PH_BEGIN EpiKV E{G.KN, G.VM};
          run_gemm(lds, G.CKV, (const bf16*)(ws + WS_WUKV), M, 2048, 256, E); }
        if (g == 0) { PH_BEGIN EpiKV E{(bf16*)(ws + WS_PROMPT + C_KNC), (bf16*)(ws + WS_PROMPT + C_VMC)};
          run_gemm(lds, (const bf16*)(ws + WS_PROMPT + C_CKVC), (const bf16*)(ws + WS_WUKV), CACHE_ROWS, 2048, 256, E); }
#endif
        GBAR();
#if PHMASK & 16
        { PH_BEGIN phase_attention(a, G, lds); }
#endif
        GBAR();
        if (g != 0) {
            { PH_BEGIN phase_diffmix(G, ((const float*)(ws + WS_TAB))[1536], a.in[13], gw, ngw, lane); }
            GBAR();
        }
        if (g == 0) {
            { PH_BEGIN phase_combine(G, (const float*)(ws + WS_PO_D), (const float*)(ws + WS_PO_M), (const float*)(ws + WS_PM), (const float*)(ws + WS_PL), ((const float*)(ws + WS_TAB))[1536], a.in[13], gw, ngw, lane); }
            GBAR();
        }
#if PHMASK & 32
        { PH_BEGIN EpiM1 E{G.GD, G.XN}; run_gemm(lds, G.DO, (const bf16*)(ws + WS_WOD), M, 1024, 1024, E); }
        { PH_BEGIN EpiM2 E{G.GM, G.XN}; run_gemm(lds, G.MO, (const bf16*)(ws + WS_WOM), M, 1024, 1024, E); }
#endif
        GBAR();
#if PHMASK & 64
        { PH_BEGIN EpiOut E{G.x, G.y, G.nvalid}; run_gemm(lds, G.XN, (const bf16*)(ws + WS_WOUT), M, 1024, 1024, E); }
#endif
        GBAR();
        { PH_BEGIN rms_rows_bf16(G.y, G.XN, a.in[22], G.nvalid, M, gw, ngw, lane); }
        GBAR();
#if PHMASK & 128
        { PH_BEGIN EpiUp E{G.U}; run_gemm(lds, G.XN, (const bf16*)(ws + WS_WUP), M, 4096, 1024, E); }
#endif
        GBAR();
#if PHMASK & 256
        { PH_BEGIN EpiDown E{G.y, G.nvalid}; run_gemm(lds, G.U, (const bf16*)(ws + WS_WDN), M, 1024, 4096, E); }
#endif
        GBAR();
        { PH_BEGIN rms_rows_f32_inplace(G.y, a.in[25], G.nvalid, gw, ngw, lane); }
    }
}

extern "C" void kernel_launch(void* const* d_in, const int* in_sizes, int n_in, void* d_out, int out_size, void* d_ws, size_t ws_size, hipStream_t stream) {
    static int grid = 0;
    if (grid == 0) {
        if (n_in != 26 || ws_size < WS_NEED) { fprintf(stderr, "kernel_launch: need 26 inputs and %zu bytes of workspace; got %d, %zu\n", (size_t)WS_NEED, n_in, ws_size); grid = -1; return; }
        int dev = 0, cus = 0, per_cu = 0;
        if (hipGetDevice(&dev) != hipSuccess || hipDeviceGetAttribute(&cus, hipDeviceAttributeMultiprocessorCount, dev) != hipSuccess) { grid = -1; return; }
        if (hipFuncSetAttribute((const void*)fwd_megakernel, hipFuncAttributeMaxDynamicSharedMemorySize, LDS_BYTES) != hipSuccess) { fprintf(stderr, "kernel_launch: hipFuncSetAttribute failed\n"); grid = -1; return; }
        if (hipOccupancyMaxActiveBlocksPerMultiprocessor(&per_cu, (const void*)fwd_megakernel, 512, LDS_BYTES) != hipSuccess || per_cu < 1) { fprintf(stderr, "kernel_launch: occupancy query says %d\n", per_cu); per_cu = 1; }
        (void)hipGetLastError();
        grid = cus;
    }
    if (grid < 0) return;
    if (hipMemsetAsync((char*)d_ws + WS_BAR, 0, 16384, stream) != hipSuccess) { fprintf(stderr, "kernel_launch: memset failed\n"); return; }
    Args a{};
    for (int i = 0; i < 26; ++i) a.in[i] = (const float*)d_in[i];
    a.out = (float*)d_out; a.ws = (unsigned char*)d_ws;
    void* args[] = {&a};
    hipError_t e = hipLaunchCooperativeKernel((const void*)fwd_megakernel, dim3(grid), dim3(512), args, LDS_BYTES, stream);
    if (e != hipSuccess) fprintf(stderr, "kernel_launch: cooperative launch failed: %s (grid %d)\n", hipGetErrorString(e), grid);
}
```

Before: 5.338 ms.

## Rework attention tile with lazy rescaling, prefetched K/V fragments and unrolled tile pipeline

The attention tile now hoists its K-fragment loads ahead of the QK MFMAs, folds the running max into the MFMA accumulator init, and prefetches V transposes double-buffered across value blocks. Online softmax rescaling becomes lazy: it triggers only when a new max exceeds the running max by a threshold. The relative bias table is shifted by the far-bucket value so the constant-bias mode needs no add. The coop loop is unrolled by two with separate register sets to overlap global loads with compute, and attention work is redistributed per XCD with balanced query-block pairing. Thread and lane ids are derived in scalar and mbcnt form to cut VGPR use. The cost is more register pressure and softmax values that can grow up to 2^8 before rescaling, plus reliance on bias-shift cancellation for correctness.

```diff
diff --git a/kernel.hip b/kernel.hip
--- a/kernel.hip
+++ b/kernel.hip
@@ -34,8 +34,8 @@
 __device__ __forceinline__ unsigned cvt_pk_bf16(float lo, float hi) { unsigned r; asm volatile("v_cvt_pk_bf16_f32 %0, %1, %2" : "=v"(r) : "v"(lo), "v"(hi)); return r; }
 typedef float f32x2 __attribute__((ext_vector_type(2)));
 template <class Epi, class Sched, bool ALIGN_EPI = false, bool SP2 = false>
-__device__ __forceinline__ void gemm_phase(PG8_LAS unsigned char* lds, const Gemm g, const Sched& S, const Epi& E) {
-    int tid_ = threadIdx.x; asm volatile("" : "+v"(tid_));
+__device__ __forceinline__ void gemm_phase(PG8_LAS unsigned char* lds, const Gemm g, const Sched& S, const Epi& E, const int tid_in) {
+    int tid_ = tid_in; asm volatile("" : "+v"(tid_));
     const int tid = tid_, wid = __builtin_amdgcn_readfirstlane(tid >> 6), lane = tid & 63, wr = wid >> 2, wc = wid & 3, fr = lane & 15, fq = lane >> 4;
     const int K = g.K, nt = K / BK;
     unsigned voffA[2], voffB[2];
@@ -337,9 +337,9 @@
 };
 
 template <class Epi>
-__device__ __forceinline__ void run_gemm(LAS unsigned char* lds, const bf16* A, const bf16* Bt, int M, int N, int K, const Epi& E) {
+__device__ __forceinline__ void run_gemm(LAS unsigned char* lds, const bf16* A, const bf16* Bt, int M, int N, int K, const Epi& E, const int tid_in) {
     pg8::Gemm g{A, Bt, M, N, K}; pg8::StaticOrder S; S.init(M, N, (int)gridDim.x, (int)blockIdx.x);
-    pg8::gemm_phase<Epi, pg8::StaticOrder, true, true>(lds, g, S, E);
+    pg8::gemm_phase<Epi, pg8::StaticOrder, true, true>(lds, g, S, E, tid_in);
 }
 
 __device__ __forceinline__ void rms_rows_bf16(const float* src, bf16* dst, const float* gain, int nvalid, int ntotal, int gw, int ngw, int lane) {
@@ -444,7 +444,7 @@
         int bucket = n;
         if (n >= 8) { int j = (31 - __clz(n * n)) - 6; bucket = 8 + j; if (bucket > 15) bucket = 15; }
         if (rel > 0) bucket += 16;
-        tab[i] = a.in[6][bucket * 8 + h] * LOG2E;
+        tab[i] = (a.in[6][bucket * 8 + h] - a.in[6][15 * 8 + h]) * LOG2E;
     }
     if (gt == 0) {
         float d1 = 0.f, d2 = 0.f;
@@ -478,79 +478,99 @@
 typedef short v4i16_t __attribute__((ext_vector_type(4)));
 __device__ __forceinline__ s16x4 vtr(const LAS unsigned char* p) { return __builtin_bit_cast(s16x4, __builtin_amdgcn_ds_read_tr16_b64_v4i16((LAS v4i16_t*)p)); }
 
-template <int DQK, int DV> struct AttnState { bf16x8 qf[DQK / 16]; f32x16 o[DV / 32]; float m, l; };
+template <int DQK, int DV> struct AttnState { bf16x8 qf[DQK / 16]; f32x16 o[DV / 32]; f32x16 negm; float m, l; };
+constexpr float ATT_THR = 8.0f;
 
 template <int DQK, int DV, bool HAS_BIAS>
-__device__ __forceinline__ void attn_tile(AttnState<DQK, DV>& st, const LAS unsigned char* Kt, const LAS unsigned char* Vt, int bias_mode, float cbias, const LAS float* tab, int rel0, int nkeys, LAS float* wsf, int lane) {
+__device__ __forceinline__ void attn_tile(AttnState<DQK, DV>& st, const LAS unsigned char* Kt, const LAS unsigned char* Vt, int bias_mode, const LAS float* tab, int rel0, int nkeys, bool first, LAS float* wsf, int lane) {
     constexpr int PK = DQK * 2 + 16, PV = DV * 2 + 64, KS = DQK / 16, NDB = DV / 32;
     const int q = lane & 31, hi = lane >> 5;
     f32x16 p0, p1;
+    const LAS unsigned char* kp = Kt + q * PK + hi * 16;
+    bf16x8 ka[KS], kb[KS];
+#pragma unroll
+    for (int ks = 0; ks < KS; ++ks) { ka[ks] = *(const LAS bf16x8*)(kp + ks * 32); kb[ks] = *(const LAS bf16x8*)(kp + 32 * PK + ks * 32); }
     if (HAS_BIAS && bias_mode == 2) {
+        asm volatile("" ::: "memory");
 #pragma unroll
         for (int r = 0; r < 16; ++r) {
             const int k = crow(r, hi);
             const int i0 = min(max(rel0 + k + 128, 0), 191), i1 = min(max(rel0 + k + 160, 0), 191);
-            p0[r] = tab[i0]; p1[r] = tab[i1];
-        }
+            p0[r] = tab[i0] + st.negm[r]; p1[r] = tab[i1] + st.negm[r];
+        }
+        p0 = __builtin_amdgcn_mfma_f32_32x32x16_bf16(ka[0], st.qf[0], p0, 0, 0, 0);
+        p1 = __builtin_amdgcn_mfma_f32_32x32x16_bf16(kb[0], st.qf[0], p1, 0, 0, 0);
     } else {
-        const float ini = (HAS_BIAS && bias_mode == 1) ? cbias : 0.f;
-#pragma unroll
-        for (int r = 0; r < 16; ++r) { p0[r] = ini; p1[r] = ini; }
-    }
-    const LAS unsigned char* kp = Kt + q * PK + hi * 16;
-#pragma unroll
-    for (int ks = 0; ks < KS; ++ks) {
-        const bf16x8 a0 = *(const LAS bf16x8*)(kp + ks * 32);
-        const bf16x8 a1 = *(const LAS bf16x8*)(kp + 32 * PK + ks * 32);
-        p0 = __builtin_amdgcn_mfma_f32_32x32x16_bf16(a0, st.qf[ks], p0, 0, 0, 0);
-        p1 = __builtin_amdgcn_mfma_f32_32x32x16_bf16(a1, st.qf[ks], p1, 0, 0, 0);
-    }
+        p0 = __builtin_amdgcn_mfma_f32_32x32x16_bf16(ka[0], st.qf[0], st.negm, 0, 0, 0);
+        p1 = __builtin_amdgcn_mfma_f32_32x32x16_bf16(kb[0], st.qf[0], st.negm, 0, 0, 0);
+    }
+#pragma unroll
+    for (int ks = 1; ks < KS; ++ks) {
+        p0 = __builtin_amdgcn_mfma_f32_32x32x16_bf16(ka[ks], st.qf[ks], p0, 0, 0, 0);
+        p1 = __builtin_amdgcn_mfma_f32_32x32x16_bf16(kb[ks], st.qf[ks], p1, 0, 0, 0);
+    }
+    const int q4 = (lane & 15) >> 2, blk = (lane >> 4) & 1, pp = lane & 3;
+    const LAS unsigned char* vp = Vt + (4 * hi + q4) * PV + (16 * blk + 4 * pp) * 2;
+    s16x4 vlo[2][4], vhi[2][4];
+#pragma unroll
+    for (int s4 = 0; s4 < 4; ++s4) { vlo[0][s4] = vtr(vp + (16 * s4) * PV); vhi[0][s4] = vtr(vp + (16 * s4 + 8) * PV); }
     __builtin_amdgcn_sched_barrier(0);
     if (nkeys < 64) {
 #pragma unroll
         for (int r = 0; r < 16; ++r) { const int k = crow(r, hi); if (k >= nkeys) p0[r] = -1e30f; if (k + 32 >= nkeys) p1[r] = -1e30f; }
     }
-    float mx = fmaxf(p0[0], p1[0]);
-#pragma unroll
-    for (int r = 1; r < 16; ++r) mx = fmaxf(mx, fmaxf(p0[r], p1[r]));
-    mx = xmax32(mx);
-    const float mnew = fmaxf(st.m, mx);
-    if (__any(mnew > st.m)) {
-        const float f = __builtin_amdgcn_exp2f(st.m - mnew);
-        st.l *= f; st.m = mnew;
+    float mxa = __builtin_fmaxf(__builtin_fmaxf(p0[0], p0[1]), p1[0]), mxb = __builtin_fmaxf(__builtin_fmaxf(p0[2], p0[3]), p1[1]);
+    mxa = __builtin_fmaxf(__builtin_fmaxf(mxa, p1[2]), p1[3]);
+#pragma unroll
+    for (int r = 4; r < 16; r += 4) {
+        mxa = __builtin_fmaxf(__builtin_fmaxf(mxa, p0[r]), p0[r + 1]); mxb = __builtin_fmaxf(__builtin_fmaxf(mxb, p0[r + 2]), p0[r + 3]);
+        mxa = __builtin_fmaxf(__builtin_fmaxf(mxa, p1[r]), p1[r + 1]); mxb = __builtin_fmaxf(__builtin_fmaxf(mxb, p1[r + 2]), p1[r + 3]);
+    }
+    const float mx = xmax32(__builtin_fmaxf(mxa, mxb));
+    if (first || __any(mx > ATT_THR)) {
+        const float dl = first ? mx : __builtin_fmaxf(mx, 0.f);
+        st.m += dl;
+#pragma unroll
+        for (int r = 0; r < 16; ++r) { st.negm[r] = -st.m; p0[r] -= dl; p1[r] -= dl; }
+        const float f = __builtin_amdgcn_exp2f(-dl);
+        st.l *= f;
         if (hi == 0) wsf[q] = f;
 #pragma unroll
         for (int r = 0; r < 16; ++r) { const float fr = wsf[crow(r, hi)];
 #pragma unroll
             for (int db = 0; db < NDB; ++db) st.o[db][r] *= fr; }
     }
-    float sum = 0.f;
-#pragma unroll
-    for (int r = 0; r < 16; ++r) { p0[r] = __builtin_amdgcn_exp2f(p0[r] - st.m); p1[r] = __builtin_amdgcn_exp2f(p1[r] - st.m); sum += p0[r] + p1[r]; }
-    st.l += sum;
+    float sum0 = 0.f, sum1 = 0.f;
+#pragma unroll
+    for (int r = 0; r < 16; ++r) { p0[r] = __builtin_amdgcn_exp2f(p0[r]); p1[r] = __builtin_amdgcn_exp2f(p1[r]); sum0 += p0[r]; sum1 += p1[r]; }
+    st.l += sum0 + sum1;
     bf16x8 pf[4];
     pf[0] = pack8(p0[0], p0[1], p0[2], p0[3], p0[4], p0[5], p0[6], p0[7]);
     pf[1] = pack8(p0[8], p0[9], p0[10], p0[11], p0[12], p0[13], p0[14], p0[15]);
     pf[2] = pack8(p1[0], p1[1], p1[2], p1[3], p1[4], p1[5], p1[6], p1[7]);
     pf[3] = pack8(p1[8], p1[9], p1[10], p1[11], p1[12], p1[13], p1[14], p1[15]);
     __builtin_amdgcn_sched_barrier(0);
-    const int q4 = (lane & 15) >> 2, blk = (lane >> 4) & 1, pp = lane & 3;
-    const LAS unsigned char* vp = Vt + (4 * hi + q4) * PV + (16 * blk + 4 * pp) * 2;
 #pragma unroll
     for (int db = 0; db < NDB; ++db) {
+        if (db + 1 < NDB) {
+#pragma unroll
+            for (int s4 = 0; s4 < 4; ++s4) { vlo[(db + 1) & 1][s4] = vtr(vp + (16 * s4) * PV + (db + 1) * 64); vhi[(db + 1) & 1][s4] = vtr(vp + (16 * s4 + 8) * PV + (db + 1) * 64); }
+        }
 #pragma unroll
         for (int s4 = 0; s4 < 4; ++s4) {
-            const s16x4 lo = vtr(vp + (16 * s4) * PV + db * 64), h4 = vtr(vp + (16 * s4 + 8) * PV + db * 64);
+            const s16x4 lo = vlo[db & 1][s4], h4 = vhi[db & 1][s4];
             const bf16x8 vb = {lo[0], lo[1], lo[2], lo[3], h4[0], h4[1], h4[2], h4[3]};
             st.o[db] = __builtin_amdgcn_mfma_f32_32x32x16_bf16(pf[s4], vb, st.o[db], 0, 0, 0);
         }
-        if (NDB > 2 && (db & 1)) __builtin_amdgcn_sched_barrier(0);
+        __builtin_amdgcn_sched_barrier(0);
     }
 }
 
 template <int DQK, int DV>
 __device__ __forceinline__ void attn_init(AttnState<DQK, DV>& st) {
-    st.m = -1e30f; st.l = 0.f;
+    st.m = 0.f; st.l = 0.f;
+#pragma unroll
+    for (int r = 0; r < 16; ++r) st.negm[r] = 0.f;
 #pragma unroll
     for (int db = 0; db < DV / 32; ++db)
 #pragma unroll
@@ -558,9 +578,9 @@
 }
 
 template <bool DIFF>
-__device__ __forceinline__ void attn_unit_coop(const Grp& G, int b, int h, int qb, LAS unsigned char* lds, float lam, const float* subln) {
+__device__ __forceinline__ void attn_unit_coop(const Grp& G, int b, int h, int qb, int n, LAS unsigned char* lds, const int tid_in) {
     constexpr int DQK = DIFF ? 64 : 96, DV = DIFF ? 128 : 64, PK = DQK * 2 + 16, PV = DV * 2 + 64, KB = 64 * PK, VB = 64 * PV, TB = KB + VB, NDB = DV / 32;
-    int tid_ = threadIdx.x; asm volatile("" : "+v"(tid_));
+    int tid_ = tid_in; asm volatile("" : "+v"(tid_));
     const int tid = tid_, lane = tid & 63, wid = __builtin_amdgcn_readfirstlane(tid >> 6), q = lane & 31, hi = lane >> 5;
     const size_t seq0 = (size_t)b * TS;
     const int qrow0 = qb * 256 + wid * 32;
@@ -568,9 +588,7 @@
     const LAS float* tab = (const LAS float*)(lds + AL_TAB) + h * 192;
     LAS float* wsf = (LAS float*)(lds + AL_WSF) + wid * 64;
     LAS unsigned char* tiles = lds + AL_TILE;
-    const float cbias = DIFF ? tab[0] : 0.f;
-#pragma unroll 1
-    for (int n = 0; n < (DIFF ? 2 : 1); ++n) {
+    {
         AttnState<DQK, DV> st; attn_init(st);
         if (DIFF) { const bf16* qp = G.QD + (seq0 + qrow0 + q) * 1024 + h * 128 + n * 64 + hi * 8;
 #pragma unroll
@@ -587,26 +605,30 @@
         const int k2dst = ((tid & 255) >> 2) * PK + 128 + (tid & 3) * 16;
         const bf16* vsrc = DIFF ? G.VD + (seq0 + (tid >> 4)) * 1024 + h * 128 + (tid & 15) * 8 : G.VM + (seq0 + (tid >> 3)) * 1024 + h * 64 + (tid & 7) * 8;
         const int vdst = DIFF ? KB + (tid >> 4) * PV + (tid & 15) * 16 : KB + (tid >> 3) * PV + (tid & 7) * 16;
-        u32x4 rk, rk2 = {0u, 0u, 0u, 0u}, rv0, rv1 = {0u, 0u, 0u, 0u};
-#define ATT_LOAD(j) do { rk = *(const u32x4*)(ksrc + (size_t)(j) * 64 * 1024); if (!DIFF && tid < 256) rk2 = *(const u32x4*)(k2src + (size_t)(j) * 64 * 32); \
-        rv0 = *(const u32x4*)(vsrc + (size_t)(j) * 64 * 1024); if (DIFF) rv1 = *(const u32x4*)(vsrc + (size_t)(j) * 64 * 1024 + 32 * 1024); } while (0)
-#define ATT_STORE(bufp) do { *(LAS u32x4*)((bufp) + kdst) = rk; if (!DIFF && tid < 256) *(LAS u32x4*)((bufp) + k2dst) = rk2; \
-        *(LAS u32x4*)((bufp) + vdst) = rv0; if (DIFF) *(LAS u32x4*)((bufp) + vdst + 32 * PV) = rv1; } while (0)
-        ATT_LOAD(0); ATT_STORE(tiles);
+        u32x4 rkA, rk2A = {0u, 0u, 0u, 0u}, rv0A, rv1A = {0u, 0u, 0u, 0u}, rkB = {0u, 0u, 0u, 0u}, rk2B = {0u, 0u, 0u, 0u}, rv0B = {0u, 0u, 0u, 0u}, rv1B = {0u, 0u, 0u, 0u};
+#define ATT_LOAD(S, j) do { rk##S = *(const u32x4*)(ksrc + (size_t)(j) * 64 * 1024); if (!DIFF && tid < 256) rk2##S = *(const u32x4*)(k2src + (size_t)(j) * 64 * 32); \
+        rv0##S = *(const u32x4*)(vsrc + (size_t)(j) * 64 * 1024); if (DIFF) rv1##S = *(const u32x4*)(vsrc + (size_t)(j) * 64 * 1024 + 32 * 1024); } while (0)
+#define ATT_STORE(S, bufp) do { *(LAS u32x4*)((bufp) + kdst) = rk##S; if (!DIFF && tid < 256) *(LAS u32x4*)((bufp) + k2dst) = rk2##S; \
+        *(LAS u32x4*)((bufp) + vdst) = rv0##S; if (DIFF) *(LAS u32x4*)((bufp) + vdst + 32 * PV) = rv1##S; } while (0)
+#define ATT_COMPUTE(j, bufp) do { if ((j) < my_nt) { const int kb_ = 64 * (j); const int mode_ = DIFF ? ((kb_ + 63 - qrow0 <= -128) ? 1 : 2) : 0; \
+        attn_tile<DQK, DV, DIFF>(st, (bufp), (bufp) + KB, mode_, tab, kb_ - (qrow0 + q), 64, (j) == 0, wsf, lane); } } while (0)
+        ATT_LOAD(A, 0); ATT_STORE(A, tiles);
         __syncthreads();
-        for (int j = 0; j < NT; ++j) {
-            LAS unsigned char* cur = tiles + (j & 1) * TB; LAS unsigned char* nxt = tiles + ((j + 1) & 1) * TB;
-            if (j + 1 < NT) ATT_LOAD(j + 1);
-            if (j < my_nt) {
-                const int kb = 64 * j;
-                const int mode = DIFF ? ((kb + 63 - qrow0 <= -128) ? 1 : 2) : 0;
-                attn_tile<DQK, DV, DIFF>(st, cur, cur + KB, mode, cbias, tab, kb - (qrow0 + q), 64, wsf, lane);
-            }
-            if (j + 1 < NT) ATT_STORE(nxt);
+        ATT_LOAD(A, 1);
+        for (int j = 0; j < NT; j += 2) {
+            LAS unsigned char* b0 = tiles + (j & 1) * TB; LAS unsigned char* b1 = tiles + ((j + 1) & 1) * TB;
+            if (j + 2 < NT) ATT_LOAD(B, j + 2);
+            ATT_COMPUTE(j, b0);
+            ATT_STORE(A, b1);
+            __syncthreads();
+            if (j + 3 < NT) ATT_LOAD(A, j + 3);
+            ATT_COMPUTE(j + 1, b1);
+            if (j + 2 < NT) ATT_STORE(B, b0);
             __syncthreads();
         }
 #undef ATT_LOAD
 #undef ATT_STORE
+#undef ATT_COMPUTE
         const float lt = xsum32(st.l);
         if (hi == 0) wsf[32 + q] = lt;
         float inv[16];
@@ -647,11 +669,10 @@
 template <bool DIFF>
 __device__ __forceinline__ void attn_unit_wave(const Grp& G, const unsigned char* cb, int b, int h, int n, int j0, int j1, int wu, float* PO, float* PM, float* PL,
                                                LAS unsigned char* wt, LAS float* wsf, const LAS float* tab0, int lane_in) {
-    int lane = lane_in; asm volatile("" : "+v"(lane));
+    int lane = lane_in; asm volatile("" : "+v"(lane)); lane &= 63;
     constexpr int DQK = DIFF ? 64 : 96, DV = DIFF ? 128 : 64, PK = DQK * 2 + 16, PV = DV * 2 + 64, KB = 64 * PK, NDB = DV / 32;
     const int q = lane & 31, hi = lane >> 5;
     const LAS float* tab = tab0 + h * 192;
-    const float cbias = DIFF ? tab[0] : 0.f;
     AttnState<DQK, DV> st; attn_init(st);
     const size_t qrow = (size_t)b * ST + q;
     if (DIFF) { const bf16* qp = G.QD + qrow * 1024 + h * 128 + n * 64 + hi * 8;
@@ -698,7 +719,7 @@
             for (int i = 0; i < 8; ++i) { const int idx = lane + 64 * i; *(LAS u32x4*)(wt + KB + (idx >> 3) * PV + (idx & 7) * 16) = t[i]; } }
         const int kb = 64 * j;
         const int mode = DIFF ? ((j <= 61) ? 1 : 2) : 0;
-        attn_tile<DQK, DV, DIFF>(st, wt, wt + KB, mode, cbias, tab, kb - (PAST + q), nkeys, wsf, lane);
+        attn_tile<DQK, DV, DIFF>(st, wt, wt + KB, mode, tab, kb - (PAST + q), nkeys, j == j0, wsf, lane);
     }
     const float lt = xsum32(st.l);
     if (hi == 0) { PM[wu * 32 + q] = st.m; PL[wu * 32 + q] = lt; }
@@ -745,8 +766,8 @@
     }
 }
 
-__device__ __forceinline__ void phase_attention(const Args& a, const Grp& G, LAS unsigned char* lds) {
-    int tid_ = threadIdx.x; asm volatile("" : "+v"(tid_));
+__device__ __forceinline__ void phase_attention(const Args& a, const Grp& G, LAS unsigned char* lds, const int tid_in) {
+    int tid_ = tid_in; asm volatile("" : "+v"(tid_));
     const int tid = tid_, lane = tid & 63, wid = __builtin_amdgcn_readfirstlane(tid >> 6);
     const float* tabg = (const float*)(a.ws + WS_TAB);
     for (int i = tid; i < 8 * 192; i += 512) ((LAS float*)(lds + AL_TAB))[i] = tabg[i];
@@ -765,31 +786,30 @@
                 if (wu < 512) {
 #if ATTMASK & 1
  const int n = (wu >> 2) & 1, h = (wu >> 3) & 7, b = wu >> 6;
-                    attn_unit_wave<true>(G, cb, b, h, n, j0, j1, wu, (float*)(a.ws + WS_PO_D), (float*)(a.ws + WS_PM), (float*)(a.ws + WS_PL), wt, wsf, tab0, lane);
+                    attn_unit_wave<true>(G, cb, b, h, n, j0, j1, wu, (float*)(a.ws + WS_PO_D), (float*)(a.ws + WS_PM), (float*)(a.ws + WS_PL), wt, wsf, tab0, tid);
 #endif
                 } else {
 #if ATTMASK & 2
  const int i2 = wu - 512; const int h = (i2 >> 2) & 15, b = i2 >> 6;
-                    attn_unit_wave<false>(G, cb, b, h, 0, j0, j1, wu, (float*)(a.ws + WS_PO_M) - (size_t)512 * 32 * 64, (float*)(a.ws + WS_PM), (float*)(a.ws + WS_PL), wt, wsf, tab0, lane);
+                    attn_unit_wave<false>(G, cb, b, h, 0, j0, j1, wu, (float*)(a.ws + WS_PO_M) - (size_t)512 * 32 * 64, (float*)(a.ws + WS_PM), (float*)(a.ws + WS_PL), wt, wsf, tab0, tid);
 #endif
                 }
             }
         }
     } else {
-        for (int v = (int)blockIdx.x; v < 256; v += (int)gridDim.x) {
-            { const int bh = v >> 1, b = bh >> 3, h = bh & 7, par = v & 1;
-                for (int i = 0; i < 4; ++i) { const int qb = par ? ((i == 0) ? 6 : (i == 1) ? 1 : (i == 2) ? 4 : 3) : ((i == 0) ? 7 : (i == 1) ? 0 : (i == 2) ? 5 : 2);
-
+        const int Gn = (int)gridDim.x, bx = (int)blockIdx.x;
+        const int vcu = (Gn % 8 == 0) ? (bx % 8) * (Gn / 8) + bx / 8 : bx;
+        for (int v = vcu; v < 256; v += Gn) {
+            const int p = v & 3;
 #if ATTMASK & 4
-                    attn_unit_coop<true>(G, b, h, qb, lds, lam, subln);
-#endif
- } }
-            { const int b = v >> 4, h = v & 15;
-
+            for (int r = 0; r < GBATCH * 8 / 64; ++r) { const int bh = r * 64 + (v >> 2), b = bh >> 3, h = bh & 7;
+                for (int n = 0; n < 2; ++n)
+                    for (int i = 0; i < 2; ++i) attn_unit_coop<true>(G, b, h, i ? p : 7 - p, n, lds, tid_in); }
+#endif
 #if ATTMASK & 8
-                for (int qb = 7; qb >= 0; --qb) attn_unit_coop<false>(G, b, h, qb, lds, lam, subln);
-#endif
- }
+            for (int r = 0; r < GBATCH * 16 / 64; ++r) { const int bh = r * 64 + (v >> 2), b = bh >> 4, h = bh & 15;
+                for (int i = 0; i < 2; ++i) attn_unit_coop<false>(G, b, h, i ? p : 7 - p, 0, lds, tid_in); }
+#endif
         }
     }
 }
@@ -838,10 +858,10 @@
     nloc = mine > 0u ? mine : 1u; nx = cnt > 0u ? cnt : 1u;
 }
 
-__device__ __forceinline__ void xcd_barrier(const XcdBarrier& b) {
+__device__ __forceinline__ void xcd_barrier(const XcdBarrier& b, const bool is_t0) {
     asm volatile("s_waitcnt vmcnt(0)" ::: "memory");
     __syncthreads();
-    if (threadIdx.x == 0) {
+    if (is_t0) {
         unsigned* bar = b.bar;
         __builtin_amdgcn_s_waitcnt(0);
         unsigned nloc = b.st[0], nx = b.st[1];
@@ -896,6 +916,7 @@
     }
     if (threadIdx.x == 0) { ((LAS unsigned*)(lds + LDS_BARST))[0] = 0u; ((LAS unsigned*)(lds + LDS_BARST))[1] = 0u; }
     __syncthreads();
+    const int s_wave = __builtin_amdgcn_readfirstlane((int)threadIdx.x >> 6);
     (void)xcd_barrier_post((unsigned*)(ka.ws + WS_BAR), (volatile LAS unsigned*)(lds + LDS_BARST));
 #if PHMASK & 1
     { const int tid = threadIdx.x, lane = tid & 63, wave = __builtin_amdgcn_readfirstlane(tid >> 6); const Args a = load_args(lds);
@@ -904,8 +925,8 @@
     grid.sync();
 
 #define GBAR() do { int z_ = 0; asm volatile("" : "+s"(z_)); XcdBarrier b_; b_.bar = (unsigned*)((unsigned char*)lds_ptr((LAS const unsigned long long*)(lds + LDS_PTAB + z_), 27) + WS_BAR); \
-    b_.x = xb_xcc_id(); b_.st = (volatile LAS unsigned*)(lds + LDS_BARST + z_); xcd_barrier(b_); } while (0)
-#define PH_BEGIN int tid_ = threadIdx.x, g_ = g; asm volatile("" : "+v"(tid_), "+s"(g_)); const int lane = tid_ & 63, wave = __builtin_amdgcn_readfirstlane(tid_ >> 6); \
+    b_.x = xb_xcc_id(); b_.st = (volatile LAS unsigned*)(lds + LDS_BARST + z_); xcd_barrier(b_, s_wave == 0 && __builtin_amdgcn_mbcnt_hi(~0u, __builtin_amdgcn_mbcnt_lo(~0u, (unsigned)z_)) == 0u); } while (0)
+#define PH_BEGIN int w_ = s_wave, g_ = g; asm volatile("" : "+s"(w_), "+s"(g_)); int zz_ = 0; asm volatile("" : "+s"(zz_)); int lane_ = (int)__builtin_amdgcn_mbcnt_hi(~0u, __builtin_amdgcn_mbcnt_lo(~0u, (unsigned)zz_)); asm volatile("" : "+v"(lane_)); const int lane = lane_, wave = w_, tid_ = w_ * 64 + lane; (void)tid_; \
     const int gw = (int)blockIdx.x * 8 + wave, ngw = (int)gridDim.x * 8; const Args a = load_args(lds); unsigned char* ws = a.ws; const float* rope = (const float*)(ws + WS_ROPE); (void)rope; const Grp G = make_grp(a, g_); const int M = G.ntiles * 256; (void)lane; (void)gw; (void)ngw; (void)M;
 #pragma unroll 1
     for (int g = 0; g < NGRP; ++g) {
@@ -913,24 +934,24 @@
         GBAR();
 #if PHMASK & 2
         { PH_BEGIN EpiIn E{G.QD, G.KD, G.VD, G.GD, G.GM, G.ZS, G.okd, G.ovd, G.nvalid, 0.125f * LOG2E};
-          run_gemm(lds, G.XN, (const bf16*)(ws + WS_WIN), M, NIN, 1024, E); }
+          run_gemm(lds, G.XN, (const bf16*)(ws + WS_WIN), M, NIN, 1024, E, tid_); }
 #endif
         GBAR();
         { PH_BEGIN phase_small(G, a.in[14], a.in[16], rope, gw, ngw, lane); }
         GBAR();
 #if PHMASK & 4
         { PH_BEGIN EpiQ E{G.QN, G.QR, rope, G.sample, 0.10206207261596575f * LOG2E};
-          run_gemm(lds, G.CQ, (const bf16*)(ws + WS_WUQ), M, 1536, 256, E); }
+          run_gemm(lds, G.CQ, (const bf16*)(ws + WS_WUQ), M, 1536, 256, E, tid_); }
 #endif
 #if PHMASK & 8
         { PH_BEGIN EpiKV E{G.KN, G.VM};
-          run_gemm(lds, G.CKV, (const bf16*)(ws + WS_WUKV), M, 2048, 256, E); }
+          run_gemm(lds, G.CKV, (const bf16*)(ws + WS_WUKV), M, 2048, 256, E, tid_); }
         if (g == 0) { PH_BEGIN EpiKV E{(bf16*)(ws + WS_PROMPT + C_KNC), (bf16*)(ws + WS_PROMPT + C_VMC)};
-          run_gemm(lds, (const bf16*)(ws + WS_PROMPT + C_CKVC), (const bf16*)(ws + WS_WUKV), CACHE_ROWS, 2048, 256, E); }
+          run_gemm(lds, (const bf16*)(ws + WS_PROMPT + C_CKVC), (const bf16*)(ws + WS_WUKV), CACHE_ROWS, 2048, 256, E, tid_); }
 #endif
         GBAR();
 #if PHMASK & 16
-        { PH_BEGIN phase_attention(a, G, lds); }
+        { PH_BEGIN phase_attention(a, G, lds, tid_); }
 #endif
         GBAR();
         if (g != 0) {
@@ -942,22 +963,22 @@
             GBAR();
         }
 #if PHMASK & 32
-        { PH_BEGIN EpiM1 E{G.GD, G.XN}; run_gemm(lds, G.DO, (const bf16*)(ws + WS_WOD), M, 1024, 1024, E); }
-        { PH_BEGIN EpiM2 E{G.GM, G.XN}; run_gemm(lds, G.MO, (const bf16*)(ws + WS_WOM), M, 1024, 1024, E); }
+        { PH_BEGIN EpiM1 E{G.GD, G.XN}; run_gemm(lds, G.DO, (const bf16*)(ws + WS_WOD), M, 1024, 1024, E, tid_); }
+        { PH_BEGIN EpiM2 E{G.GM, G.XN}; run_gemm(lds, G.MO, (const bf16*)(ws + WS_WOM), M, 1024, 1024, E, tid_); }
 #endif
         GBAR();
 #if PHMASK & 64
-        { PH_BEGIN EpiOut E{G.x, G.y, G.nvalid}; run_gemm(lds, G.XN, (const bf16*)(ws + WS_WOUT), M, 1024, 1024, E); }
+        { PH_BEGIN EpiOut E{G.x, G.y, G.nvalid}; run_gemm(lds, G.XN, (const bf16*)(ws + WS_WOUT), M, 1024, 1024, E, tid_); }
 #endif
         GBAR();
         { PH_BEGIN rms_rows_bf16(G.y, G.XN, a.in[22], G.nvalid, M, gw, ngw, lane); }
         GBAR();
 #if PHMASK & 128
-        { PH_BEGIN EpiUp E{G.U}; run_gemm(lds, G.XN, (const bf16*)(ws + WS_WUP), M, 4096, 1024, E); }
+        { PH_BEGIN EpiUp E{G.U}; run_gemm(lds, G.XN, (const bf16*)(ws + WS_WUP), M, 4096, 1024, E, tid_); }
 #endif
         GBAR();
 #if PHMASK & 256
-        { PH_BEGIN EpiDown E{G.y, G.nvalid}; run_gemm(lds, G.U, (const bf16*)(ws + WS_WDN), M, 1024, 4096, E); }
+        { PH_BEGIN EpiDown E{G.y, G.nvalid}; run_gemm(lds, G.U, (const bf16*)(ws + WS_WDN), M, 1024, 4096, E, tid_); }
 #endif
         GBAR();
         { PH_BEGIN rms_rows_f32_inplace(G.y, a.in[25], G.nvalid, gw, ngw, lane); }
```

Measured after the change: 5.009 ms. -6.2%, faster.
